# Kernel tuning notes

Measured on AMD Instinct MI355X. Metric: run time of the kernel, lower is better.

## Reference

```python
"""Hybrid streaming encoder: one inference step of DEPTH layers for two request groups that share the same weights.

Per layer (parallel-branch mixer with learned per-channel sigmoid merge gates):
  n  = RMSNorm(x)
  z  = n @ w_in          (one combined projection; columns split into HGRN2 q|f|i|g, conv B|C|h, merge gates zA|zB)
  oA = HGRN2(q, f, i) * silu(g)          (gated linear recurrence with state expansion, per-token causal)
  oB = B * conv3_causal(C * h)           (short gated depthwise convolution)
  x  = x + (sig(zA) * (oA @ w_branch_a) + sig(zB) * (oB @ w_branch_b)) @ w_out
  x  = x + SwiGLU(RMSNorm(x))
  x  = x + sigmoid(RMSNorm(x) @ w_ple_gate) * (p[layer] @ w_ple)
final RMSNorm.

Inputs:
  x_prompt (BATCH, SEQ, D_MODEL), x_sample (DEC_BATCH, DEC_SEQ, D_MODEL)
  p_prompt (DEPTH, BATCH, SEQ, PLE_DIM), p_sample (DEPTH, DEC_BATCH, DEC_SEQ, PLE_DIM)
  state_hgrn (DEPTH, DEC_BATCH, HG_HEADS, HG_DK, HG_DV)   carried HGRN2 matrix state
  state_conv (DEPTH, DEC_BATCH, CONV_W-1, CONV_DIM)       last CONV_W-1 conv input rows
  weights (see setup_inputs)
Returns the tuple:
  y_prompt (BATCH, SEQ, D_MODEL), y_sample (DEC_BATCH, DEC_SEQ, D_MODEL),
  new_hgrn_prompt (DEPTH, BATCH, HG_HEADS, HG_DK, HG_DV), new_conv_prompt (DEPTH, BATCH, CONV_W-1, CONV_DIM),
  new_hgrn_sample (DEPTH, DEC_BATCH, HG_HEADS, HG_DK, HG_DV), new_conv_sample (DEPTH, DEC_BATCH, CONV_W-1, CONV_DIM)
"""
import jax, jax.numpy as jnp
from jax import lax

D_MODEL = 1024
BATCH = 4
SEQ = 4096
DEPTH = 1
DEC_BATCH = 16
DEC_SEQ = 64

CHUNK = 64
HG_HEADS = 8
HG_DK = 128
HG_DV = D_MODEL // HG_HEADS
HG_F = HG_HEADS * HG_DK
HG_V = HG_HEADS * HG_DV
CONV_DIM = 1024
CONV_W = 3
D_FF = ((8 * D_MODEL // 3 + 255) // 256) * 256
PLE_DIM = 256
EPS = 1e-6
IN_SPLITS = (HG_F, 2 * HG_F, 2 * HG_F + HG_V, 2 * HG_F + 2 * HG_V,
             2 * HG_F + 2 * HG_V + CONV_DIM, 2 * HG_F + 2 * HG_V + 2 * CONV_DIM,
             2 * HG_F + 2 * HG_V + 3 * CONV_DIM, 2 * HG_F + 2 * HG_V + 3 * CONV_DIM + D_MODEL)
IN_COLS = 2 * HG_F + 2 * HG_V + 3 * CONV_DIM + 2 * D_MODEL


def rmsnorm(x, g):
    xf = x.astype(jnp.float32)
    y = xf * lax.rsqrt(jnp.mean(xf * xf, axis=-1, keepdims=True) + EPS)
    return (y * g.astype(jnp.float32)).astype(x.dtype)


def hgrn_block(S, q, k, v, logf):
    c = q.shape[2]
    bcum = jnp.cumsum(logf, axis=2)
    causal = jnp.tril(jnp.ones((c, c), dtype=bool))[None, None, :, :, None]
    diff = bcum[:, :, :, None, :] - bcum[:, :, None, :, :]
    decay = jnp.exp(jnp.where(causal, diff, -jnp.inf))
    scores = jnp.einsum('bhtk,bhtsk,bhsk->bhts', q, decay, k)
    o = (jnp.einsum('bhts,bhsv->bhtv', scores, v)
         + jnp.einsum('bhtk,bhkv->bhtv', q * jnp.exp(bcum), S))
    blast = bcum[:, :, -1:, :]
    S_new = (jnp.exp(blast[:, :, 0, :])[..., None] * S
             + jnp.einsum('bhsk,bhsv->bhkv', k * jnp.exp(blast - bcum), v))
    return S_new, o


def hgrn2(q_raw, f_raw, i_raw, g_raw, lb, S0, g_norm):
    b, t, _ = q_raw.shape
    c = min(CHUNK, t)
    n = t // c

    def blocks(a, d):
        return a.astype(jnp.float32).reshape(b, n, c, HG_HEADS, d).transpose(1, 0, 3, 2, 4)

    fz = f_raw.astype(jnp.float32)
    logf = jnp.log(lb + (1.0 - lb) * jax.nn.sigmoid(fz))
    k = (1.0 - lb) * jax.nn.sigmoid(-fz)
    q = jax.nn.silu(q_raw.astype(jnp.float32)) * HG_DK ** -0.5
    xs = (blocks(q, HG_DK), blocks(k, HG_DK), blocks(i_raw, HG_DV), blocks(logf, HG_DK))

    def step(S, blk):
        return hgrn_block(S, *blk)

    S_fin, o = lax.scan(step, S0.astype(jnp.float32), xs)
    o = o.transpose(1, 0, 3, 2, 4).reshape(b, t, HG_HEADS, HG_DV)
    o = rmsnorm(o, g_norm).reshape(b, t, HG_V)
    return (o * jax.nn.silu(g_raw.astype(jnp.float32))).astype(q_raw.dtype), S_fin


def short_conv(u, buf, w):
    t = u.shape[1]
    full = jnp.concatenate([buf.astype(u.dtype), u], axis=1)
    y = w[0] * full[:, 0:t]
    for j in range(1, CONV_W):
        y = y + w[j] * full[:, j:j + t]
    return y, full[:, t:]


def layer(x, p, S0, buf, lb, norm_mix, w_in, conv_w, hg_norm, w_branch_a, w_branch_b,
          w_out, norm_ffn, w_gate_up, w_down, norm_ple, w_ple, w_ple_gate):
    n = rmsnorm(x, norm_mix)
    z = n @ w_in
    q_raw, f_raw, i_raw, g_raw, b_g, c_g, h_c, za, zb = jnp.split(z, IN_SPLITS, axis=-1)
    o_a, S_new = hgrn2(q_raw, f_raw, i_raw, g_raw, lb, S0, hg_norm)
    conv_out, buf_new = short_conv(c_g * h_c, buf, conv_w)
    o_b = b_g * conv_out
    mix = jax.nn.sigmoid(za) * (o_a @ w_branch_a) + jax.nn.sigmoid(zb) * (o_b @ w_branch_b)
    x = x + mix @ w_out
    gate, up = jnp.split(rmsnorm(x, norm_ffn) @ w_gate_up, 2, axis=-1)
    x = x + (jax.nn.silu(gate) * up) @ w_down
    x = x + jax.nn.sigmoid(rmsnorm(x, norm_ple) @ w_ple_gate) * (p @ w_ple)
    return x, S_new, buf_new


def setup_inputs(seed: int = 0) -> dict:
    key = jax.random.key(seed)
    ks = jax.random.split(key, 21)

    def nrm(k, shape, scale):
        return jax.random.normal(k, shape, jnp.float32) * scale

    return {
        'x_prompt': nrm(ks[0], (BATCH, SEQ, D_MODEL), 1.0),
        'x_sample': nrm(ks[1], (DEC_BATCH, DEC_SEQ, D_MODEL), 1.0),
        'p_prompt': nrm(ks[2], (DEPTH, BATCH, SEQ, PLE_DIM), 1.0),
        'p_sample': nrm(ks[3], (DEPTH, DEC_BATCH, DEC_SEQ, PLE_DIM), 1.0),
        'state_hgrn': nrm(ks[4], (DEPTH, DEC_BATCH, HG_HEADS, HG_DK, HG_DV), 0.5),
        'state_conv': nrm(ks[5], (DEPTH, DEC_BATCH, CONV_W - 1, CONV_DIM), 1.0),
        'lower_bounds': nrm(ks[6], (DEPTH + 1, HG_F), 1.0),
        'norm_mix': 1.0 + nrm(ks[7], (DEPTH, D_MODEL), 0.01),
        'w_in': nrm(ks[8], (DEPTH, D_MODEL, IN_COLS), D_MODEL ** -0.5),
        'conv_w': nrm(ks[9], (DEPTH, CONV_W, CONV_DIM), CONV_W ** -0.5),
        'hg_norm': 1.0 + nrm(ks[10], (DEPTH, HG_DV), 0.01),
        'w_branch_a': nrm(ks[11], (DEPTH, HG_V, D_MODEL), HG_V ** -0.5),
        'w_branch_b': nrm(ks[12], (DEPTH, CONV_DIM, D_MODEL), CONV_DIM ** -0.5),
        'w_out': nrm(ks[13], (DEPTH, D_MODEL, D_MODEL), D_MODEL ** -0.5),
        'norm_ffn': 1.0 + nrm(ks[14], (DEPTH, D_MODEL), 0.01),
        'w_gate_up': nrm(ks[15], (DEPTH, D_MODEL, 2 * D_FF), D_MODEL ** -0.5),
        'w_down': nrm(ks[16], (DEPTH, D_FF, D_MODEL), D_FF ** -0.5),
        'norm_ple': 1.0 + nrm(ks[17], (DEPTH, D_MODEL), 0.01),
        'w_ple': nrm(ks[18], (DEPTH, PLE_DIM, D_MODEL), PLE_DIM ** -0.5),
        'w_ple_gate': nrm(ks[19], (DEPTH, D_MODEL, D_MODEL), D_MODEL ** -0.5),
        'norm_final': 1.0 + nrm(ks[20], (D_MODEL,), 0.01),
    }


def reference(x_prompt, x_sample, p_prompt, p_sample, state_hgrn, state_conv, lower_bounds,
              norm_mix, w_in, conv_w, hg_norm, w_branch_a, w_branch_b, w_out, norm_ffn,
              w_gate_up, w_down, norm_ple, w_ple, w_ple_gate, norm_final):
    lb_all = jnp.cumsum(jax.nn.softmax(lower_bounds.astype(jnp.float32), axis=0), axis=0)
    b = x_prompt.shape[0]
    hp, hs = x_prompt, x_sample
    hgrn_p, conv_p, hgrn_s, conv_s = [], [], [], []
    for l in range(DEPTH):
        w = (lb_all[l], norm_mix[l], w_in[l], conv_w[l], hg_norm[l], w_branch_a[l], w_branch_b[l],
             w_out[l], norm_ffn[l], w_gate_up[l], w_down[l], norm_ple[l], w_ple[l], w_ple_gate[l])
        S0 = jnp.zeros((b, HG_HEADS, HG_DK, HG_DV), jnp.float32)
        buf0 = jnp.zeros((b, CONV_W - 1, CONV_DIM), x_prompt.dtype)
        hp, Sp, cp = layer(hp, p_prompt[l], S0, buf0, *w)
        hs, Ss, cs = layer(hs, p_sample[l], state_hgrn[l], state_conv[l], *w)
        hgrn_p.append(Sp.astype(state_hgrn.dtype))
        conv_p.append(cp.astype(state_conv.dtype))
        hgrn_s.append(Ss.astype(state_hgrn.dtype))
        conv_s.append(cs.astype(state_conv.dtype))
    y_prompt = rmsnorm(hp, norm_final)
    y_sample = rmsnorm(hs, norm_final)
    return (y_prompt, y_sample, jnp.stack(hgrn_p), jnp.stack(conv_p), jnp.stack(hgrn_s), jnp.stack(conv_s))
```

## Files before the change

### kernel.hip

```cpp
#include <hip/hip_runtime.h>
#include <hip/hip_cooperative_groups.h>
#include <cstdio>
namespace cg = cooperative_groups;

#define LAS __attribute__((address_space(3)))
typedef unsigned short bf16_t;
typedef short bf16x8 __attribute__((ext_vector_type(8)));
typedef short s16x4 __attribute__((ext_vector_type(4)));
typedef float f32x4 __attribute__((ext_vector_type(4)));
typedef unsigned u32x4 __attribute__((ext_vector_type(4)));
typedef unsigned u32x2 __attribute__((ext_vector_type(2)));
typedef _Float16 h16x8 __attribute__((ext_vector_type(8)));

constexpr int DM = 1024, MP = 16384, MS = 1024, MT = MP + MS;
constexpr int NIN = 9216, DFF = 2816, PLE = 256;
constexpr int NCHUNK = MT / 64, NITEM = NCHUNK * 8;
constexpr float EPS = 1e-6f;
constexpr size_t A1 = (size_t)MT * DM * 2;

constexpr size_t WS_S0 = 0, WS_S1 = A1, WS_S2 = 2 * A1, WS_S3 = 3 * A1, WS_S4 = 4 * A1, WS_S5 = 5 * A1, WS_S6 = 6 * A1, WS_TAIL = 7 * A1;
constexpr size_t M_RSS = WS_S6;
constexpr size_t M_DK = WS_S6 + 524288;
constexpr size_t M_LB = WS_S6 + 1572864;
constexpr size_t M_BTA = WS_S6 + 2097152, M_BTB = M_BTA + 2097152, M_BTO = M_BTB + 2097152, M_BTPG = M_BTO + 2097152;
constexpr size_t M_BTGU = M_BTPG + 2097152, M_BTD = M_BTGU + (size_t)2 * DFF * DM * 2, M_BTPLE = M_BTD + (size_t)DM * DFF * 2;
constexpr size_t M_BAR = M_BTPLE + (size_t)DM * PLE * 2;
static_assert(M_BAR + 16384 <= WS_TAIL, "misc slot overflow");
constexpr size_t WS_NEED = WS_TAIL + (size_t)NIN * DM * 2;

constexpr size_t O_HP = (size_t)MT * DM, O_CP = O_HP + 4 * 8 * 128 * 128, O_HS = O_CP + 4 * 2 * 1024, O_CS = O_HS + (size_t)16 * 8 * 128 * 128;

constexpr int LDS_BYTES = 155648;

struct Params {
    const float *x_prompt, *x_sample, *p_prompt, *p_sample, *state_hgrn, *state_conv, *lower_bounds, *norm_mix, *w_in, *conv_w, *hg_norm,
        *w_a, *w_b, *w_out, *norm_ffn, *w_gu, *w_down, *norm_ple, *w_ple, *w_pg, *norm_final;
    float* out; unsigned char* ws;
};

__device__ __forceinline__ unsigned pk2(float lo, float hi) { unsigned r; asm("v_cvt_pk_bf16_f32 %0, %1, %2" : "=v"(r) : "v"(lo), "v"(hi)); return r; }
__device__ __forceinline__ float bflo(unsigned u) { return __uint_as_float(u << 16); }
__device__ __forceinline__ float bfhi(unsigned u) { return __uint_as_float(u & 0xffff0000u); }
__device__ __forceinline__ float sigm(float z) { return __builtin_amdgcn_rcpf(1.0f + __expf(-z)); }
__device__ __forceinline__ float wave_sum(float v) {
#pragma unroll
    for (int o = 1; o < 64; o <<= 1) v += __shfl_xor(v, o);
    return v;
}
__device__ __forceinline__ void unpack8(const u32x4 w, float (&f)[8]) {
    f[0] = bflo(w.x); f[1] = bfhi(w.x); f[2] = bflo(w.y); f[3] = bfhi(w.y); f[4] = bflo(w.z); f[5] = bfhi(w.z); f[6] = bflo(w.w); f[7] = bfhi(w.w);
}
__device__ __forceinline__ u32x4 pack8(const float (&f)[8]) { u32x4 w; w.x = pk2(f[0], f[1]); w.y = pk2(f[2], f[3]); w.z = pk2(f[4], f[5]); w.w = pk2(f[6], f[7]); return w; }

constexpr int BM = 256, BK = 64, HALF = 128, HTB = HALF * BK * 2, NXCD = 8, WGM = 8;
__device__ __forceinline__ int lds_byte(int r, int c) { const int st = (r >> 4) * 2 + (c >> 5), rr = r & 15, cc = c & 31, ob = rr * 64 + cc * 2; return st * 1024 + (ob ^ (((ob >> 9) & 1) << 5)); }
__device__ __forceinline__ void stage_rc(int b, int& R, int& C) { const int st = b / 1024, sb = b % 1024, swz = sb ^ (((sb >> 9) & 1) << 5); R = (st >> 1) * 16 + swz / 64; C = (st & 1) * 32 + (swz % 64) / 2; }
__device__ __forceinline__ int perm32(int rho) { const int n = rho >> 4, i = rho & 15; return 8 * (i >> 2) + 4 * n + (i & 3); }

struct Unit { const char* A; const char* B; int pm, pn, part; };

struct SchedTiles {
    const char* A; const char* B; size_t tstep; int nM, nN, pn0, G, c;
    __device__ __forceinline__ bool next(int i, Unit& u) const {
        const int nwg = nM * nN; const long L = (long)i * G + c; if (L >= nwg) return false;
        int wgid = (int)L; { const int q = nwg / NXCD, r = nwg % NXCD, xcd = wgid % NXCD, off = wgid / NXCD; wgid = (xcd < r ? xcd * (q + 1) : r * (q + 1) + (xcd - r) * q) + off; }
        const int nig = WGM * nN, gid = wgid / nig, fm = gid * WGM, gsz = (nM - fm) < WGM ? (nM - fm) : WGM;
        u.pm = fm + ((wgid % nig) % gsz); u.pn = pn0 + (wgid % nig) / gsz; u.part = 1;
        u.A = A + (size_t)u.pm * tstep; u.B = B + (size_t)u.pn * tstep; return true;
    }
};
struct SchedBranch {
    const char *A0, *B0, *A1p, *B1; size_t tstep; int nM, nN, G, c;
    __device__ __forceinline__ bool next(int i, Unit& u) const {
        const int t = (i >> 1) * G + c; if (t >= nM * nN) return false;
        u.part = i & 1; u.pm = t / nN; u.pn = t % nN;
        u.A = (u.part ? A1p : A0) + (size_t)u.pm * tstep; u.B = (u.part ? B1 : B0) + (size_t)u.pn * tstep; return true;
    }
};

typedef f32x4 Acc[2][2][4][2];

template <class Epi, class Sched>
__device__ __forceinline__ void gemm_phase(LAS unsigned char* lds, const int K, const Sched& S, const Epi& E) {
    const int tid = threadIdx.x, wid = __builtin_amdgcn_readfirstlane(tid >> 6), lane = tid & 63, wr = wid >> 2, wc = wid & 3, fr = lane & 15, fq = lane >> 4;
    const int nt = K / BK;
    unsigned voffA[2], voffB[2];
#pragma unroll
    for (int i = 0; i < 2; ++i) { int R, C; stage_rc(tid * 16 + i * 8192, R, C); const int Rb = (R & ~31) + perm32(R & 31);
        voffA[i] = (unsigned)(R * K + C) * 2u; voffB[i] = (unsigned)(Rb * K + C) * 2u; }
    const size_t kstep = (size_t)(BK * 2);
    const size_t hstep = (size_t)HALF * K * 2;
    const unsigned ldsw = (unsigned)wid * 1024u;
    const int aoff = lds_byte(wr * 64 + fr, fq * 8), boff = lds_byte(wc * 32 + fr, fq * 8);
#define PG8_SA(b, h) (((b) * 2 + (h)) * HTB)
#define PG8_SB(b, h) ((4 + (b) * 2 + (h)) * HTB)
#define PG8_STAGE(bufoff, gbase, voff) do { _Pragma("unroll") for (int _i = 0; _i < 2; ++_i) \
        __builtin_amdgcn_global_load_lds((const unsigned*)((const char*)(gbase) + (voff)[_i]), (LAS unsigned*)(lds + (bufoff) + ldsw + _i * 8192), 16, 0, 0); } while (0)
#define PG8_LDA(dst, b, h) do { _Pragma("unroll") for (int m = 0; m < 4; ++m) _Pragma("unroll") for (int k = 0; k < 2; ++k) dst[m][k] = *(const LAS bf16x8*)(lds + PG8_SA(b, h) + aoff + m * 2048 + k * 1024); } while (0)
#define PG8_LDB(dst, b, h) do { _Pragma("unroll") for (int n = 0; n < 2; ++n) _Pragma("unroll") for (int k = 0; k < 2; ++k) dst[n][k] = *(const LAS bf16x8*)(lds + PG8_SB(b, h) + boff + n * 2048 + k * 1024); } while (0)
#define PG8_MMA(ai, bj, At, Bt) do { __builtin_amdgcn_s_setprio(1); _Pragma("unroll") for (int m = 0; m < 4; ++m) _Pragma("unroll") for (int n = 0; n < 2; ++n) _Pragma("unroll") for (int k = 0; k < 2; ++k) \
        acc[ai][bj][m][n] = __builtin_amdgcn_mfma_f32_16x16x32_bf16(Bt[n][k], At[m][k], acc[ai][bj][m][n], 0, 0, 0); __builtin_amdgcn_s_setprio(0); } while (0)
#define PG8_WAIT_V(n) asm volatile("s_waitcnt vmcnt(" #n ")" ::: "memory")
#define PG8_WAIT_L(n) asm volatile("s_waitcnt lgkmcnt(" #n ")" ::: "memory")
#define PG8_BAR __builtin_amdgcn_s_barrier()
#define PG8_SCHED __builtin_amdgcn_sched_barrier(0)
    Unit cur, nxt; int ui = 0;
    if (!S.next(0, cur)) return;
    Acc acc;
#pragma unroll
    for (int a = 0; a < 2; ++a)
#pragma unroll
        for (int b = 0; b < 2; ++b)
#pragma unroll
            for (int m = 0; m < 4; ++m)
#pragma unroll
                for (int n = 0; n < 2; ++n) acc[a][b][m][n] = (f32x4){0.f, 0.f, 0.f, 0.f};
    bf16x8 At[4][2], B0[2][2], B1[2][2];
    const char* cA = cur.A; const char* cB = cur.B;
    PG8_STAGE(PG8_SB(0, 0), cB, voffB); PG8_STAGE(PG8_SA(0, 0), cA, voffA); PG8_STAGE(PG8_SB(0, 1), cB + hstep, voffB); PG8_STAGE(PG8_SA(0, 1), cA + hstep, voffA);
    if (wr == 1) PG8_BAR;
    PG8_WAIT_V(4); PG8_BAR;
    PG8_STAGE(PG8_SB(1, 0), cB + kstep, voffB); PG8_STAGE(PG8_SA(1, 0), cA + kstep, voffA); PG8_STAGE(PG8_SB(1, 1), cB + hstep + kstep, voffB);
    PG8_WAIT_V(6); PG8_BAR;
    for (;;) {
        const bool has_next = S.next(ui + 1, nxt);
        const char* nA = has_next ? nxt.A : cA; const char* nB = has_next ? nxt.B : cB;
        for (int t = 0; t < nt; t += 2) {
            const bool last = (t == nt - 2);
            const char* a1 = cA + (size_t)(t + 1) * kstep;
            const char* a2 = last ? nA : cA + (size_t)(t + 2) * kstep; const char* b2 = last ? nB : cB + (size_t)(t + 2) * kstep;
            const char* a3 = a2 + kstep; const char* b3 = b2 + kstep;
            PG8_LDB(B0, 0, 0); PG8_SCHED; PG8_LDA(At, 0, 0); PG8_STAGE(PG8_SA(1, 1), a1 + hstep, voffA);
            PG8_WAIT_L(8); PG8_BAR; PG8_WAIT_L(0); PG8_MMA(0, 0, At, B0); PG8_BAR; PG8_SCHED;
            PG8_LDB(B1, 0, 1); PG8_STAGE(PG8_SB(0, 0), b2, voffB);
            PG8_BAR; PG8_WAIT_L(0); PG8_MMA(0, 1, At, B1); PG8_BAR;
            PG8_LDA(At, 0, 1); PG8_STAGE(PG8_SA(0, 0), a2, voffA);
            PG8_BAR; PG8_WAIT_L(0); PG8_MMA(1, 0, At, B0); PG8_BAR; PG8_SCHED;
            PG8_STAGE(PG8_SB(0, 1), b2 + hstep, voffB);
            PG8_WAIT_V(6); PG8_BAR; PG8_MMA(1, 1, At, B1); PG8_BAR;
            PG8_LDB(B0, 1, 0); PG8_SCHED; PG8_LDA(At, 1, 0); PG8_STAGE(PG8_SA(0, 1), a2 + hstep, voffA);
            PG8_WAIT_L(8); PG8_BAR; PG8_WAIT_L(0); PG8_MMA(0, 0, At, B0); PG8_BAR; PG8_SCHED;
            PG8_LDB(B1, 1, 1); PG8_STAGE(PG8_SB(1, 0), b3, voffB);
            PG8_BAR; PG8_WAIT_L(0); PG8_MMA(0, 1, At, B1); PG8_BAR;
            PG8_LDA(At, 1, 1); PG8_STAGE(PG8_SA(1, 0), a3, voffA);
            PG8_BAR; PG8_WAIT_L(0); PG8_MMA(1, 0, At, B0); PG8_BAR; PG8_SCHED;
            PG8_STAGE(PG8_SB(1, 1), b3 + hstep, voffB);
            PG8_WAIT_V(6); PG8_BAR; PG8_MMA(1, 1, At, B1); PG8_BAR;
        }
        const bool keep = E(acc, cur, wr, wc, fr, fq);
        if (!has_next) break;
        if (!keep) {
#pragma unroll
            for (int a = 0; a < 2; ++a)
#pragma unroll
                for (int b = 0; b < 2; ++b)
#pragma unroll
                    for (int m = 0; m < 4; ++m)
#pragma unroll
                        for (int n = 0; n < 2; ++n) acc[a][b][m][n] = (f32x4){0.f, 0.f, 0.f, 0.f};
        }
        cur = nxt; cA = nA; cB = nB; ++ui;
    }
    PG8_WAIT_V(0);
    if (wr == 0) PG8_BAR;
    PG8_BAR;
#undef PG8_SA
#undef PG8_SB
#undef PG8_STAGE
#undef PG8_LDA
#undef PG8_LDB
#undef PG8_MMA
#undef PG8_WAIT_V
#undef PG8_WAIT_L
#undef PG8_BAR
#undef PG8_SCHED
}

#define EPI_ROWS for (int ai = 0; ai < 2; ++ai) _Pragma("unroll") for (int m = 0; m < 4; ++m)
#define EPI_ROW (u.pm * 256 + ai * 128 + wr * 64 + m * 16 + fr)
#define EPI_COLT(bj) ((bj) * 128 + wc * 32 + 8 * fq)

struct Epi1 {
    const float* rss0; const float* lbv; unsigned char* ws; unsigned char* outb;
    template <int ACT> __device__ __forceinline__ void body(const Acc& acc, const Unit& u, int wr, int wc, int fr, int fq, unsigned char* base, int scol, float scale) const {
#pragma unroll
        EPI_ROWS { const int row = EPI_ROW; const float rs = rsqrtf(rss0[row] * (1.0f / DM) + EPS);
#pragma unroll
            for (int bj = 0; bj < 2; ++bj) { const int col = scol + EPI_COLT(bj); float v[8];
#pragma unroll
                for (int j = 0; j < 4; ++j) { v[j] = acc[ai][bj][m][0][j] * rs; v[4 + j] = acc[ai][bj][m][1][j] * rs; }
                if (ACT == 0) {
#pragma unroll
                    for (int j = 0; j < 8; ++j) v[j] = v[j] * sigm(v[j]) * scale;
                } else if (ACT == 1) {
                    const f32x4 l0 = *(const f32x4*)(lbv + col), l1 = *(const f32x4*)(lbv + col + 4);
                    const float lb[8] = {l0[0], l0[1], l0[2], l0[3], l1[0], l1[1], l1[2], l1[3]};
                    h16x8 hv;
#pragma unroll
                    for (int j = 0; j < 8; ++j) hv[j] = (_Float16)__logf(lb[j] + (1.0f - lb[j]) * sigm(v[j]));
                    *(h16x8*)(base + ((size_t)row * DM + col) * 2) = hv; continue;
                } else if (ACT == 3) {
#pragma unroll
                    for (int j = 0; j < 8; ++j) v[j] = sigm(v[j]);
                }
                *(u32x4*)(base + ((size_t)row * DM + col) * 2) = pack8(v); } }
    }
    __device__ __forceinline__ bool operator()(Acc& acc, const Unit& u, int wr, int wc, int fr, int fq) const {
        const int sec = u.pn >> 2, scol = (u.pn & 3) * 256;
        unsigned char* base = sec == 0 ? outb : sec == 1 ? ws + WS_S1 : sec == 2 ? ws + WS_S2 : sec == 3 ? outb + A1 : sec == 4 ? ws + WS_S3 : sec == 5 ? ws + WS_S4 : sec == 6 ? ws + WS_S5 : sec == 7 ? ws + WS_S1 : ws + WS_S2;
        if (sec == 0) body<0>(acc, u, wr, wc, fr, fq, base, scol, 0.08838834764831845f);
        else if (sec == 1) body<1>(acc, u, wr, wc, fr, fq, base, scol, 1.f);
        else if (sec == 3) body<0>(acc, u, wr, wc, fr, fq, base, scol, 1.f);
        else if (sec >= 7) body<3>(acc, u, wr, wc, fr, fq, base, scol, 1.f);
        else body<2>(acc, u, wr, wc, fr, fq, base, scol, 1.f);
        return false;
    }
};

struct EpiBr {
    const unsigned char* SA; const unsigned char* SB; unsigned char* MIX;
    __device__ __forceinline__ bool operator()(Acc& acc, const Unit& u, int wr, int wc, int fr, int fq) const {
#pragma unroll
        EPI_ROWS { const int row = EPI_ROW;
#pragma unroll
            for (int bj = 0; bj < 2; ++bj) { const size_t e = ((size_t)row * DM + u.pn * 256 + EPI_COLT(bj)) * 2;
                float sb[8]; unpack8(*(const u32x4*)(SB + e), sb);
                if (u.part == 0) { float sa[8]; unpack8(*(const u32x4*)(SA + e), sa);
#pragma unroll
                    for (int j = 0; j < 4; ++j) { acc[ai][bj][m][0][j] *= sa[j] * __builtin_amdgcn_rcpf(sb[j]); acc[ai][bj][m][1][j] *= sa[4 + j] * __builtin_amdgcn_rcpf(sb[4 + j]); }
                } else { float v[8];
#pragma unroll
                    for (int j = 0; j < 4; ++j) { v[j] = acc[ai][bj][m][0][j] * sb[j]; v[4 + j] = acc[ai][bj][m][1][j] * sb[4 + j]; }
                    *(u32x4*)(MIX + e) = pack8(v); } } }
        return u.part == 0;
    }
};

struct EpiRes {
    const float* xi_p; const float* xi_s; float* xo; unsigned char* xob; float* rss;
    __device__ __forceinline__ bool operator()(Acc& acc, const Unit& u, int wr, int wc, int fr, int fq) const {
#pragma unroll
        EPI_ROWS { const int row = EPI_ROW; float part = 0.f;
            const float* xr = row < MP ? xi_p + (size_t)row * DM : xi_s + (size_t)(row - MP) * DM;
#pragma unroll
            for (int bj = 0; bj < 2; ++bj) { const int col = u.pn * 256 + EPI_COLT(bj);
                const f32x4 x0 = *(const f32x4*)(xr + col), x1 = *(const f32x4*)(xr + col + 4);
                const f32x4 y0 = x0 + acc[ai][bj][m][0], y1 = x1 + acc[ai][bj][m][1];
                *(f32x4*)(xo + (size_t)row * DM + col) = y0; *(f32x4*)(xo + (size_t)row * DM + col + 4) = y1;
                float v[8] = {y0[0], y0[1], y0[2], y0[3], y1[0], y1[1], y1[2], y1[3]};
#pragma unroll
                for (int j = 0; j < 8; ++j) part += v[j] * v[j];
                *(u32x4*)(xob + ((size_t)row * DM + col) * 2) = pack8(v); }
            part += __shfl_xor(part, 16); part += __shfl_xor(part, 32);
            if (fq == 0) atomicAdd(rss + row, part); }
        return false;
    }
};

struct EpiGU {
    const float* rss; unsigned char* H;
    __device__ __forceinline__ bool operator()(Acc& acc, const Unit& u, int wr, int wc, int fr, int fq) const {
#pragma unroll
        EPI_ROWS { const int row = EPI_ROW; const float rs = rsqrtf(rss[row] * (1.0f / DM) + EPS); float v[8];
#pragma unroll
            for (int j = 0; j < 4; ++j) { const float g0 = acc[ai][0][m][0][j] * rs, g1 = acc[ai][0][m][1][j] * rs;
                v[j] = g0 * sigm(g0) * (acc[ai][1][m][0][j] * rs); v[4 + j] = g1 * sigm(g1) * (acc[ai][1][m][1][j] * rs); }
            *(u32x4*)(H + ((size_t)row * DFF + u.pn * 128 + wc * 32 + 8 * fq) * 2) = pack8(v); }
        return false;
    }
};

struct EpiF32 {
    float* C;
    __device__ __forceinline__ bool operator()(Acc& acc, const Unit& u, int wr, int wc, int fr, int fq) const {
#pragma unroll
        EPI_ROWS { const int row = EPI_ROW;
#pragma unroll
            for (int bj = 0; bj < 2; ++bj) { float* d = C + (size_t)row * DM + u.pn * 256 + EPI_COLT(bj); *(f32x4*)d = acc[ai][bj][m][0]; *(f32x4*)(d + 4) = acc[ai][bj][m][1]; } }
        return false;
    }
};

struct EpiPG {
    const float* rss2; const float* x2; float* uo; float* rss3;
    __device__ __forceinline__ bool operator()(Acc& acc, const Unit& u, int wr, int wc, int fr, int fq) const {
#pragma unroll
        EPI_ROWS { const int row = EPI_ROW; const float rs = rsqrtf(rss2[row] * (1.0f / DM) + EPS); float part = 0.f;
#pragma unroll
            for (int bj = 0; bj < 2; ++bj) { const size_t e = (size_t)row * DM + u.pn * 256 + EPI_COLT(bj);
#pragma unroll
                for (int n = 0; n < 2; ++n) { const f32x4 xx = *(const f32x4*)(x2 + e + 4 * n), uu = *(const f32x4*)(uo + e + 4 * n); f32x4 y;
#pragma unroll
                    for (int j = 0; j < 4; ++j) { y[j] = xx[j] + sigm(acc[ai][bj][m][n][j] * rs) * uu[j]; part += y[j] * y[j]; }
                    *(f32x4*)(uo + e + 4 * n) = y; } }
            part += __shfl_xor(part, 16); part += __shfl_xor(part, 32);
            if (fq == 0) atomicAdd(rss3 + row, part); }
        return false;
    }
};

__device__ __forceinline__ void transpose_item(const float* W, int K, int N, int k0, int srccol0, const float* gain, bf16_t* WT, int dstrow0, LAS float* scr, int lane) {
#pragma unroll 8
    for (int i = 0; i < 32; ++i) { const int kk = 2 * i + (lane >> 5); float w = W[(size_t)(k0 + kk) * N + srccol0 + (lane & 31)]; if (gain) w *= gain[k0 + kk]; scr[kk * 33 + (lane & 31)] = w; }
    asm volatile("s_waitcnt lgkmcnt(0)" ::: "memory");
    const int c = lane & 7;
#pragma unroll
    for (int j = 0; j < 4; ++j) { const int n = (lane >> 3) + 8 * j; const LAS float* s = scr + (8 * c) * 33 + n;
        u32x4 o; o.x = pk2(s[0 * 33], s[1 * 33]); o.y = pk2(s[2 * 33], s[3 * 33]); o.z = pk2(s[4 * 33], s[5 * 33]); o.w = pk2(s[6 * 33], s[7 * 33]);
        *(u32x4*)(WT + (size_t)(dstrow0 + n) * K + k0 + 8 * c) = o; }
    asm volatile("s_waitcnt lgkmcnt(0)" ::: "memory");
}

__device__ __forceinline__ void phase_prep(const Params& p, LAS unsigned char* lds) {
    const int tid = threadIdx.x, wave = tid >> 6, lane = tid & 63;
    const int gw = blockIdx.x * 8 + wave, NGW = gridDim.x * 8;
    unsigned char* ws = p.ws;
    float* rss = (float*)(ws + M_RSS);
    for (int row = gw; row < MT; row += NGW) {
        const float* xr = row < MP ? p.x_prompt + (size_t)row * DM : p.x_sample + (size_t)(row - MP) * DM;
        f32x4 v[4]; float s = 0.f;
#pragma unroll
        for (int j = 0; j < 4; ++j) { v[j] = *(const f32x4*)(xr + 4 * lane + 256 * j); s += (v[j][0] * v[j][0] + v[j][1] * v[j][1]) + (v[j][2] * v[j][2] + v[j][3] * v[j][3]); }
        s = wave_sum(s);
        bf16_t* xb = (bf16_t*)(ws + WS_S0) + (size_t)row * DM;
#pragma unroll
        for (int j = 0; j < 4; ++j) { u32x2 o; o.x = pk2(v[j][0], v[j][1]); o.y = pk2(v[j][2], v[j][3]); *(u32x2*)(xb + 4 * lane + 256 * j) = o; }
        if (lane == 0) { rss[row] = s; rss[MT + row] = 0.f; rss[2 * MT + row] = 0.f; rss[3 * MT + row] = 0.f; }
    }
    if (blockIdx.x == 0) { float* lbv = (float*)(ws + M_LB); for (int c = tid; c < 1024; c += 512) lbv[c] = 1.0f / (1.0f + __expf(p.lower_bounds[1024 + c] - p.lower_bounds[c])); }
    LAS float* scr = (LAS float*)(lds + wave * 8448);
    constexpr int I_IN = 16 * (NIN / 32), I_SQ = 16 * 32, I_GU = 16 * (2 * DFF / 32), I_D = (DFF / 64) * 32, I_PLE = (PLE / 64) * 32;
    constexpr int NIT = I_IN + 4 * I_SQ + I_GU + I_D + I_PLE;
    for (int it = gw; it < NIT; it += NGW) {
        int r = it;
        if (r < I_IN) { const int nb = r % (NIN / 32), kb = r / (NIN / 32); transpose_item(p.w_in, DM, NIN, kb * 64, nb * 32, p.norm_mix, (bf16_t*)(ws + WS_TAIL), nb * 32, scr, lane); continue; } r -= I_IN;
        if (r < 4 * I_SQ) { const int w = r / I_SQ, q = r % I_SQ, nb = q % 32, kb = q / 32;
            const float* W = w == 0 ? p.w_a : w == 1 ? p.w_b : w == 2 ? p.w_out : p.w_pg; const float* g = w == 3 ? p.norm_ple : nullptr;
            bf16_t* D = (bf16_t*)(ws + (w == 0 ? M_BTA : w == 1 ? M_BTB : w == 2 ? M_BTO : M_BTPG));
            transpose_item(W, DM, DM, kb * 64, nb * 32, g, D, nb * 32, scr, lane); continue; } r -= 4 * I_SQ;
        if (r < I_GU) { const int nb = r % (2 * DFF / 32), kb = r / (2 * DFF / 32); const int n0 = nb * 32, pn = n0 >> 8, bj = (n0 >> 7) & 1, j0 = n0 & 127;
            transpose_item(p.w_gu, DM, 2 * DFF, kb * 64, bj * DFF + pn * 128 + j0, p.norm_ffn, (bf16_t*)(ws + M_BTGU), n0, scr, lane); continue; } r -= I_GU;
        if (r < I_D) { const int nb = r % 32, kb = r / 32; transpose_item(p.w_down, DFF, DM, kb * 64, nb * 32, nullptr, (bf16_t*)(ws + M_BTD), nb * 32, scr, lane); continue; } r -= I_D;
        { const int nb = r % 32, kb = r / 32; transpose_item(p.w_ple, PLE, DM, kb * 64, nb * 32, nullptr, (bf16_t*)(ws + M_BTPLE), nb * 32, scr, lane); }
    }
}

__device__ __forceinline__ void phase_pconv(const Params& p) {
    const size_t n4 = (size_t)MT * PLE / 4;
    u32x2* dst = (u32x2*)(p.ws + WS_TAIL);
    for (size_t i = (size_t)blockIdx.x * 512 + threadIdx.x; i < n4; i += (size_t)gridDim.x * 512) {
        const size_t e = i * 4; const float* src = e < (size_t)MP * PLE ? p.p_prompt + e : p.p_sample + (e - (size_t)MP * PLE);
        const f32x4 v = *(const f32x4*)src; u32x2 o; o.x = pk2(v[0], v[1]); o.y = pk2(v[2], v[3]); dst[i] = o;
    }
}

__device__ __forceinline__ void phase_conv(const Params& p) {
    unsigned char* ws = p.ws;
    unsigned char* Bg = ws + WS_S3; const unsigned char* Cg = ws + WS_S4; const unsigned char* Hc = ws + WS_S5;
    const int ntask = (MT / 8) * 128;
    for (int task = blockIdx.x * 512 + threadIdx.x; task < ntask; task += gridDim.x * 512) {
        const int run = task >> 7, c0 = (task & 127) * 8, t0 = run * 8;
        const bool prm = t0 < MP; const int tl = prm ? (t0 & 4095) : ((t0 - MP) & 63), T = prm ? 4096 : 64, sq = prm ? (t0 >> 12) : ((t0 - MP) >> 6);
        float w0[8], w1[8], w2[8], u1[8], u2[8];
#pragma unroll
        for (int j = 0; j < 8; ++j) { w0[j] = p.conv_w[c0 + j]; w1[j] = p.conv_w[1024 + c0 + j]; w2[j] = p.conv_w[2048 + c0 + j]; }
        if (tl == 0) {
            if (prm) {
#pragma unroll
                for (int j = 0; j < 8; ++j) { u1[j] = 0.f; u2[j] = 0.f; }
            } else {
#pragma unroll
                for (int j = 0; j < 8; ++j) { u2[j] = p.state_conv[(size_t)(sq * 2 + 0) * 1024 + c0 + j]; u1[j] = p.state_conv[(size_t)(sq * 2 + 1) * 1024 + c0 + j]; }
            }
        } else {
            float a[8], b[8];
            size_t e = ((size_t)(t0 - 1) * DM + c0) * 2; unpack8(*(const u32x4*)(Cg + e), a); unpack8(*(const u32x4*)(Hc + e), b);
#pragma unroll
            for (int j = 0; j < 8; ++j) u1[j] = a[j] * b[j];
            e = ((size_t)(t0 - 2) * DM + c0) * 2; unpack8(*(const u32x4*)(Cg + e), a); unpack8(*(const u32x4*)(Hc + e), b);
#pragma unroll
            for (int j = 0; j < 8; ++j) u2[j] = a[j] * b[j];
        }
#pragma unroll
        for (int r = 0; r < 8; ++r) {
            const size_t e = ((size_t)(t0 + r) * DM + c0) * 2; float a[8], b[8], g[8], u0[8], y[8];
            unpack8(*(const u32x4*)(Cg + e), a); unpack8(*(const u32x4*)(Hc + e), b); unpack8(*(const u32x4*)(Bg + e), g);
#pragma unroll
            for (int j = 0; j < 8; ++j) { u0[j] = a[j] * b[j]; y[j] = g[j] * (w0[j] * u2[j] + w1[j] * u1[j] + w2[j] * u0[j]); u2[j] = u1[j]; u1[j] = u0[j]; }
            *(u32x4*)(Bg + e) = pack8(y);
            const int tt = tl + r;
            if (tt >= T - 2) { float* o = p.out + (prm ? O_CP : O_CS) + (size_t)(sq * 2 + (tt - (T - 2))) * 1024 + c0;
                *(f32x4*)o = (f32x4){u0[0], u0[1], u0[2], u0[3]}; *(f32x4*)(o + 4) = (f32x4){u0[4], u0[5], u0[6], u0[7]}; }
        }
    }
}

constexpr int L_BC = 0;
constexpr int L_QH = 32768;
constexpr int L_QT = L_QH + 17408;
constexpr int L_KH = L_QT + 17408;
constexpr int L_VV = L_KH + 17408;
constexpr int L_PP = L_VV + 17408;
constexpr int L_SM = L_PP + 9216;
constexpr int L_O = L_SM + 3072;
static_assert(L_O + 64 * 132 * 4 <= LDS_BYTES - 16, "LDS");

__device__ __forceinline__ bf16x8 tr_frag(const LAS bf16_t* base, int stride, int s0, int v0, int lane) {
    const int fq = lane >> 4, i = lane & 15, q = i >> 2, pp = i & 3;
    const LAS bf16_t* a = base + (s0 + fq * 8 + q) * stride + v0 + 4 * pp;
    const s16x4 lo = __builtin_amdgcn_ds_read_tr16_b64_v4i16((LAS s16x4*)a);
    const s16x4 hi = __builtin_amdgcn_ds_read_tr16_b64_v4i16((LAS s16x4*)(a + 4 * stride));
    return (bf16x8){lo[0], lo[1], lo[2], lo[3], hi[0], hi[1], hi[2], hi[3]};
}

__device__ __forceinline__ void hg_load(const Params& p, LAS unsigned char* lds, int row0, int h) {
    const int tid = threadIdx.x;
    const unsigned char* LOGF = p.ws + WS_S1; const unsigned char* V = p.ws + WS_S2;
    LAS float* BC = (LAS float*)(lds + L_BC); LAS bf16_t* VV = (LAS bf16_t*)(lds + L_VV);
#pragma unroll
    for (int i = 0; i < 2; ++i) { const int v = tid + 512 * i, t = v >> 4, c8 = (v & 15) * 8; const size_t e = ((size_t)(row0 + t) * DM + h * 128 + c8) * 2;
        const h16x8 lf = *(const h16x8*)(LOGF + e); const u32x4 vv = *(const u32x4*)(V + e);
        *(LAS f32x4*)(BC + t * 128 + c8) = (f32x4){(float)lf[0], (float)lf[1], (float)lf[2], (float)lf[3]};
        *(LAS f32x4*)(BC + t * 128 + c8 + 4) = (f32x4){(float)lf[4], (float)lf[5], (float)lf[6], (float)lf[7]};
        *(LAS u32x4*)(VV + t * 136 + c8) = vv; }
}

__device__ __forceinline__ void phase_U(const Params& p, LAS unsigned char* lds) {
    const int tid = threadIdx.x, wave = tid >> 6, lane = tid & 63, fr = lane & 15, fq = lane >> 4;
    LAS float* BC = (LAS float*)(lds + L_BC); LAS bf16_t* KT = (LAS bf16_t*)(lds + L_KH); LAS bf16_t* VV = (LAS bf16_t*)(lds + L_VV);
    LAS float* segtot = (LAS float*)(lds + L_SM); LAS float* dkv = segtot + 640;
    bf16_t* UT = (bf16_t*)(p.ws + WS_S4); float* DK = (float*)(p.ws + M_DK);
    for (int it = blockIdx.x; it < NITEM; it += gridDim.x) {
        const int ci = it >> 3, h = it & 7, row0 = ci * 64;
        hg_load(p, lds, row0, h);
        __syncthreads();
        const int ch = tid & 127, seg = tid >> 7;
        float kk[16], bl[16]; float run = 0.f;
#pragma unroll
        for (int j = 0; j < 16; ++j) { const float lf = BC[(seg * 16 + j) * 128 + ch]; kk[j] = 1.0f - __expf(lf); run += lf; bl[j] = run; }
        segtot[seg * 128 + ch] = run;
        __syncthreads();
        const float s0 = segtot[ch], s1 = segtot[128 + ch], s2 = segtot[256 + ch], s3 = segtot[384 + ch];
        const float blast = (s0 + s1) + (s2 + s3);
        const float off = seg == 0 ? 0.f : seg == 1 ? s0 : seg == 2 ? s0 + s1 : s0 + s1 + s2;
        float kv[16];
#pragma unroll
        for (int j = 0; j < 16; ++j) kv[j] = kk[j] * __expf(blast - (off + bl[j]));
        u32x4 w0, w1; w0.x = pk2(kv[0], kv[1]); w0.y = pk2(kv[2], kv[3]); w0.z = pk2(kv[4], kv[5]); w0.w = pk2(kv[6], kv[7]);
        w1.x = pk2(kv[8], kv[9]); w1.y = pk2(kv[10], kv[11]); w1.z = pk2(kv[12], kv[13]); w1.w = pk2(kv[14], kv[15]);
        *(LAS u32x4*)(KT + ch * 72 + seg * 16) = w0; *(LAS u32x4*)(KT + ch * 72 + seg * 16 + 8) = w1;
        if (seg == 0) { const float dk = __expf(blast); dkv[ch] = dk; if (ci < 256) DK[(size_t)it * 128 + ch] = dk; }
        __syncthreads();
        const int kb = wave;
        bf16x8 a[2];
#pragma unroll
        for (int ss = 0; ss < 2; ++ss) a[ss] = *(const LAS bf16x8*)(KT + (kb * 16 + fr) * 72 + ss * 32 + fq * 8);
        const int k4 = kb * 16 + fq * 4;
        const f32x4 dk4 = *(const LAS f32x4*)(dkv + k4);
#pragma unroll
        for (int vb = 0; vb < 8; ++vb) {
            f32x4 acc = (f32x4){0.f, 0.f, 0.f, 0.f};
#pragma unroll
            for (int ss = 0; ss < 2; ++ss) { const bf16x8 b = tr_frag(VV, 136, ss * 32, vb * 16, lane); acc = __builtin_amdgcn_mfma_f32_16x16x32_bf16(a[ss], b, acc, 0, 0, 0); }
            const int v = vb * 16 + fr;
            bf16_t* ut = UT + (size_t)it * 16384 + v * 128 + k4;
            if (ci < 256) { u32x2 o; o.x = pk2(acc[0], acc[1]); o.y = pk2(acc[2], acc[3]); *(u32x2*)ut = o; }
            else { const int sb = ci - 256; const size_t sbase = ((size_t)(sb * 8 + h) * 128 + k4) * 128 + v; float s[4];
#pragma unroll
                for (int j = 0; j < 4; ++j) { s[j] = p.state_hgrn[sbase + (size_t)j * 128]; p.out[O_HS + sbase + (size_t)j * 128] = dk4[j] * s[j] + acc[j]; }
                u32x2 o; o.x = pk2(s[0], s[1]); o.y = pk2(s[2], s[3]); *(u32x2*)ut = o; }
        }
        __syncthreads();
    }
}

__device__ __forceinline__ void phase_scan(const Params& p) {
    bf16_t* UT = (bf16_t*)(p.ws + WS_S4); const float* DK = (const float*)(p.ws + M_DK);
    for (int gid = blockIdx.x * 512 + threadIdx.x; gid < 32 * 4096; gid += gridDim.x * 512) {
        const int e4 = gid & 4095, bh = gid >> 12, b = bh >> 3, h = bh & 7, v = e4 >> 5, k4 = (e4 & 31) * 4;
        f32x4 S = (f32x4){0.f, 0.f, 0.f, 0.f};
        for (int c0 = 0; c0 < 64; c0 += 8) {
            u32x2 uu[8]; f32x4 dd[8];
#pragma unroll
            for (int i = 0; i < 8; ++i) { const size_t it = (size_t)((b * 64 + c0 + i) * 8 + h); uu[i] = *(const u32x2*)(UT + it * 16384 + e4 * 4); dd[i] = *(const f32x4*)(DK + it * 128 + k4); }
#pragma unroll
            for (int i = 0; i < 8; ++i) { const size_t it = (size_t)((b * 64 + c0 + i) * 8 + h);
                u32x2 o; o.x = pk2(S[0], S[1]); o.y = pk2(S[2], S[3]); *(u32x2*)(UT + it * 16384 + e4 * 4) = o;
                S[0] = dd[i][0] * S[0] + bflo(uu[i].x); S[1] = dd[i][1] * S[1] + bfhi(uu[i].x); S[2] = dd[i][2] * S[2] + bflo(uu[i].y); S[3] = dd[i][3] * S[3] + bfhi(uu[i].y); }
        }
        float* o = p.out + O_HP + ((size_t)(b * 8 + h) * 128 + k4) * 128 + v;
#pragma unroll
        for (int j = 0; j < 4; ++j) o[(size_t)j * 128] = S[j];
    }
}

__device__ __forceinline__ void phase_O(const Params& p, LAS unsigned char* lds) {
    const int tid = threadIdx.x, wave = tid >> 6, lane = tid & 63, fr = lane & 15, fq = lane >> 4;
    LAS float* BC = (LAS float*)(lds + L_BC); LAS bf16_t* QH = (LAS bf16_t*)(lds + L_QH); LAS bf16_t* QT = (LAS bf16_t*)(lds + L_QT);
    LAS bf16_t* KH = (LAS bf16_t*)(lds + L_KH); LAS bf16_t* VV = (LAS bf16_t*)(lds + L_VV); LAS bf16_t* PP = (LAS bf16_t*)(lds + L_PP);
    LAS float* segtot = (LAS float*)(lds + L_SM); LAS float* rvec = segtot + 512; LAS float* OO = (LAS float*)(lds + L_O);
    const bf16_t* ST = (const bf16_t*)(p.ws + WS_S4);
    unsigned char* Q = (unsigned char*)p.out; const unsigned char* G = (const unsigned char*)p.out + A1;
    for (int it = blockIdx.x; it < NITEM; it += gridDim.x) {
        const int ci = it >> 3, h = it & 7, row0 = ci * 64;
        hg_load(p, lds, row0, h);
        __syncthreads();
        { const int ch = tid & 127, seg = tid >> 7;
            float kk[16], bl[16]; float run = 0.f;
#pragma unroll
            for (int j = 0; j < 16; ++j) { const float lf = BC[(seg * 16 + j) * 128 + ch]; kk[j] = 1.0f - __expf(lf); run += lf; bl[j] = run; }
            segtot[seg * 128 + ch] = run;
            __syncthreads();
            const float s0 = segtot[ch], s1 = segtot[128 + ch], s2 = segtot[256 + ch];
            const float r = s0 + s1;
            const float off = seg == 0 ? 0.f : seg == 1 ? s0 : seg == 2 ? s0 + s1 : s0 + s1 + s2;
#pragma unroll
            for (int j = 0; j < 16; ++j) { const float bc = off + bl[j]; const int t = seg * 16 + j; BC[t * 128 + ch] = bc;
                const float kv = kk[j] * __expf(fminf(r - bc, 80.f)); KH[t * 136 + ch] = (bf16_t)(pk2(kv, 0.f) & 0xffffu); }
            if (seg == 0) rvec[ch] = r;
        }
        __syncthreads();
#pragma unroll
        for (int i = 0; i < 2; ++i) { const int v = tid + 512 * i, t = v >> 4, c8 = (v & 15) * 8; float q[8], qh[8], qt[8];
            unpack8(*(const u32x4*)(Q + ((size_t)(row0 + t) * DM + h * 128 + c8) * 2), q);
#pragma unroll
            for (int j = 0; j < 8; ++j) { const float bc = BC[t * 128 + c8 + j]; qh[j] = q[j] * __expf(fmaxf(bc - rvec[c8 + j], -80.f)); qt[j] = q[j] * __expf(bc); }
            *(LAS u32x4*)(QH + t * 136 + c8) = pack8(qh); *(LAS u32x4*)(QT + t * 136 + c8) = pack8(qt); }
        __syncthreads();
        const int tb = wave >> 1;
#pragma unroll
        for (int sbi = 0; sbi < 2; ++sbi) { const int sb = (wave & 1) * 2 + sbi; f32x4 acc = (f32x4){0.f, 0.f, 0.f, 0.f};
            if (sb <= tb) {
#pragma unroll
                for (int k = 0; k < 4; ++k) { const bf16x8 a = *(const LAS bf16x8*)(QH + (tb * 16 + fr) * 136 + k * 32 + fq * 8), b = *(const LAS bf16x8*)(KH + (sb * 16 + fr) * 136 + k * 32 + fq * 8);
                    acc = __builtin_amdgcn_mfma_f32_16x16x32_bf16(b, a, acc, 0, 0, 0); }
#pragma unroll
                for (int j = 0; j < 4; ++j) acc[j] = (sb * 16 + fq * 4 + j <= tb * 16 + fr) ? acc[j] : 0.f;
            }
            u32x2 o; o.x = pk2(acc[0], acc[1]); o.y = pk2(acc[2], acc[3]); *(LAS u32x2*)(PP + (tb * 16 + fr) * 72 + sb * 16 + fq * 4) = o; }
        __syncthreads();
        { bf16x8 pa[2], qa[4];
#pragma unroll
            for (int ss = 0; ss < 2; ++ss) pa[ss] = *(const LAS bf16x8*)(PP + (tb * 16 + fr) * 72 + ss * 32 + fq * 8);
#pragma unroll
            for (int k = 0; k < 4; ++k) qa[k] = *(const LAS bf16x8*)(QT + (tb * 16 + fr) * 136 + k * 32 + fq * 8);
#pragma unroll
            for (int vi = 0; vi < 4; ++vi) { const int vb = (wave & 1) * 4 + vi; f32x4 acc = (f32x4){0.f, 0.f, 0.f, 0.f};
                bf16x8 sf[4];
#pragma unroll
                for (int k = 0; k < 4; ++k) sf[k] = *(const bf16x8*)(ST + (size_t)it * 16384 + (vb * 16 + fr) * 128 + k * 32 + fq * 8);
#pragma unroll
                for (int ss = 0; ss < 2; ++ss) { const bf16x8 vf = tr_frag(VV, 136, ss * 32, vb * 16, lane); acc = __builtin_amdgcn_mfma_f32_16x16x32_bf16(vf, pa[ss], acc, 0, 0, 0); }
#pragma unroll
                for (int k = 0; k < 4; ++k) acc = __builtin_amdgcn_mfma_f32_16x16x32_bf16(sf[k], qa[k], acc, 0, 0, 0);
                *(LAS f32x4*)(OO + (tb * 16 + fr) * 132 + vb * 16 + fq * 4) = acc; }
        }
        __syncthreads();
        { const int t = tid >> 3, part = tid & 7; float o[16]; float ss = 0.f;
#pragma unroll
            for (int j = 0; j < 4; ++j) { const f32x4 x = *(const LAS f32x4*)(OO + t * 132 + part * 16 + 4 * j); o[4 * j] = x[0]; o[4 * j + 1] = x[1]; o[4 * j + 2] = x[2]; o[4 * j + 3] = x[3]; ss += (x[0] * x[0] + x[1] * x[1]) + (x[2] * x[2] + x[3] * x[3]); }
            ss += __shfl_xor(ss, 1); ss += __shfl_xor(ss, 2); ss += __shfl_xor(ss, 4);
            const float rstd = rsqrtf(ss * (1.0f / 128.f) + EPS);
            const size_t e = ((size_t)(row0 + t) * DM + h * 128 + part * 16) * 2;
#pragma unroll
            for (int hh = 0; hh < 2; ++hh) { float g[8], y[8]; unpack8(*(const u32x4*)(G + e + hh * 16), g);
#pragma unroll
                for (int j = 0; j < 8; ++j) y[j] = o[hh * 8 + j] * rstd * p.hg_norm[part * 16 + hh * 8 + j] * g[j];
                *(u32x4*)(Q + e + hh * 16) = pack8(y); }
        }
        __syncthreads();
    }
}

__device__ __forceinline__ void phase_final(const Params& p) {
    const int wave = threadIdx.x >> 6, lane = threadIdx.x & 63; const float* rss3 = (const float*)(p.ws + M_RSS) + 3 * MT;
    for (int row = blockIdx.x * 8 + wave; row < MT; row += gridDim.x * 8) {
        const float rs = rsqrtf(rss3[row] * (1.0f / DM) + EPS); float* y = p.out + (size_t)row * DM;
#pragma unroll
        for (int j = 0; j < 4; ++j) { f32x4 v = *(f32x4*)(y + 4 * lane + 256 * j); const f32x4 g = *(const f32x4*)(p.norm_final + 4 * lane + 256 * j);
            v[0] *= rs * g[0]; v[1] *= rs * g[1]; v[2] *= rs * g[2]; v[3] *= rs * g[3]; *(f32x4*)(y + 4 * lane + 256 * j) = v; }
    }
}

#define XB_TMO      128
#define XB_XCNT(j)  (256  + 64 * (j))
#define XB_XSUB(j)  (1280 + 64 * (j))
#define XB_XGEN(j)  (2304 + 64 * (j))
#define XB_TOP      3328
#define XB_TOPGEN   3392
#define XCD_BAR_WORDS 3456
#define XB_SPIN_CAP (1u << 18)
__device__ __forceinline__ unsigned xb_ld(unsigned* p)              { return __hip_atomic_load(p, __ATOMIC_RELAXED, __HIP_MEMORY_SCOPE_AGENT); }
__device__ __forceinline__ unsigned xb_add(unsigned* p, unsigned v) { return __hip_atomic_fetch_add(p, v, __ATOMIC_RELAXED, __HIP_MEMORY_SCOPE_AGENT); }
__device__ __forceinline__ unsigned xb_xcc_id() { return (unsigned)__builtin_amdgcn_s_getreg((3 << 11) | 20) & 0xFu; }
#define XB_SPIN(cond, bar) do { unsigned _sp = 0; while (cond) { __builtin_amdgcn_s_sleep(1); \
    if ((++_sp & 255u) == 0u) { if (xb_ld(&(bar)[XB_TMO])) break; if (_sp > XB_SPIN_CAP) { atomicAdd(&(bar)[XB_TMO], 1u); break; } } } } while (0)
struct XcdBarrier { unsigned* bar; unsigned x; volatile LAS unsigned* st; };
__device__ __forceinline__ XcdBarrier xcd_barrier_post(unsigned* bar, volatile LAS unsigned* st) {
    XcdBarrier b; b.bar = bar; b.x = xb_xcc_id(); b.st = st;
    if (threadIdx.x == 0) (void)xb_add(&bar[XB_XCNT(b.x)], 1u);
    return b;
}
__device__ __forceinline__ void xcd_barrier_complete(unsigned* bar, unsigned x, unsigned& nloc, unsigned& nx) {
    const unsigned G = gridDim.x * gridDim.y * gridDim.z;
    unsigned sum, cnt, mine, sp = 0u;
    for (;;) {
        sum = 0u; cnt = 0u; mine = 0u;
#pragma unroll
        for (unsigned j = 0; j < 16; ++j) { const unsigned c = xb_ld(&bar[XB_XCNT(j)]); sum += c; cnt += (c > 0u) ? 1u : 0u; mine = (j == x) ? c : mine; }
        if (sum == G) break;
        __builtin_amdgcn_s_sleep(1);
        if ((++sp & 255u) == 0u) { if (xb_ld(&bar[XB_TMO])) break; if (sp > XB_SPIN_CAP) { atomicAdd(&bar[XB_TMO], 1u); break; } }
    }
    nloc = mine > 0u ? mine : 1u; nx = cnt > 0u ? cnt : 1u;
}
__device__ __forceinline__ void xcd_barrier(const XcdBarrier& b) {
    asm volatile("s_waitcnt vmcnt(0)" ::: "memory");
    __syncthreads();
    if (threadIdx.x == 0) {
        unsigned* bar = b.bar;
        __builtin_amdgcn_s_waitcnt(0);
        unsigned nloc = b.st[0], nx = b.st[1];
        if (nloc == 0u) { xcd_barrier_complete(bar, b.x, nloc, nx); b.st[0] = nloc; b.st[1] = nx; }
        const unsigned old = xb_add(&bar[XB_XSUB(b.x)], 1u);
        const unsigned gen = old / nloc;
        if (old + 1u == (gen + 1u) * nloc) {
            __builtin_amdgcn_fence(__ATOMIC_RELEASE, "agent");
            asm volatile("s_waitcnt vmcnt(0)" ::: "memory");
            const unsigned og = xb_add(&bar[XB_TOP], 1u);
            const unsigned tg = og / nx;
            if (og + 1u == (tg + 1u) * nx) xb_add(&bar[XB_TOPGEN], 1u);
            else XB_SPIN(xb_ld(&bar[XB_TOPGEN]) == tg, bar);
            __builtin_amdgcn_fence(__ATOMIC_ACQUIRE, "agent");
            xb_add(&bar[XB_XGEN(b.x)], 1u);
            asm volatile("s_waitcnt vmcnt(0)" ::: "memory");
        } else {
            XB_SPIN(xb_ld(&bar[XB_XGEN(b.x)]) == gen, bar);
            __builtin_amdgcn_fence(__ATOMIC_ACQUIRE, "agent");
            asm volatile("s_waitcnt vmcnt(0)" ::: "memory");
        }
    }
    __syncthreads();
}

__global__ void __launch_bounds__(512, 2) hgrn2_shortconv_fwd(Params p) {
    extern __shared__ __attribute__((aligned(16))) unsigned char smem[];
    LAS unsigned char* lds = (LAS unsigned char*)smem;
    cg::grid_group grid = cg::this_grid();
    unsigned char* ws = p.ws; unsigned char* outb = (unsigned char*)p.out;
    float* rss = (float*)(ws + M_RSS);
    const int G = gridDim.x, c = blockIdx.x;
    const size_t ts1024 = (size_t)256 * 1024 * 2;

    volatile LAS unsigned* xbw = (volatile LAS unsigned*)(lds + LDS_BYTES - 16);
    if (threadIdx.x == 0) { xbw[0] = 0u; xbw[1] = 0u; xbw[2] = 0u; xbw[3] = 0u; }
    __syncthreads();
    const XcdBarrier xb = xcd_barrier_post((unsigned*)(ws + M_BAR), xbw);
    if (p.ws == nullptr) grid.sync();
    phase_prep(p, lds);
    xcd_barrier(xb);
    {
        SchedTiles S{(const char*)(ws + WS_S0), (const char*)(ws + WS_TAIL), ts1024, MT / 256, 28, 0, G, c};
        Epi1 E{rss, (const float*)(ws + M_LB), ws, outb};
        gemm_phase(lds, 1024, S, E);
    }
    xcd_barrier(xb);
    phase_conv(p);
    xcd_barrier(xb);
    phase_U(p, lds);
    xcd_barrier(xb);
    phase_scan(p);
    xcd_barrier(xb);
    phase_O(p, lds);
    xcd_barrier(xb);
    {
        SchedTiles S{(const char*)(ws + WS_S0), (const char*)(ws + WS_TAIL), ts1024, MT / 256, 8, 28, G, c};
        Epi1 E{rss, (const float*)(ws + M_LB), ws, outb};
        gemm_phase(lds, 1024, S, E);
    }
    xcd_barrier(xb);
    phase_pconv(p);
    {
        SchedBranch S{(const char*)outb, (const char*)(ws + M_BTA), (const char*)(ws + WS_S3), (const char*)(ws + M_BTB), ts1024, MT / 256, 4, G, c};
        EpiBr E{ws + WS_S1, ws + WS_S2, ws + WS_S5};
        gemm_phase(lds, 1024, S, E);
    }
    xcd_barrier(xb);
    {
        SchedTiles S{(const char*)(ws + WS_S5), (const char*)(ws + M_BTO), ts1024, MT / 256, 4, 0, G, c};
        EpiRes E{p.x_prompt, p.x_sample, (float*)(ws + WS_S0), ws + WS_S2, rss + MT};
        gemm_phase(lds, 1024, S, E);
    }
    xcd_barrier(xb);
    {
        SchedTiles S{(const char*)(ws + WS_S2), (const char*)(ws + M_BTGU), ts1024, MT / 256, 22, 0, G, c};
        EpiGU E{rss + MT, ws + WS_S3};
        gemm_phase(lds, 1024, S, E);
    }
    xcd_barrier(xb);
    {
        SchedTiles S{(const char*)(ws + WS_S3), (const char*)(ws + M_BTD), (size_t)256 * DFF * 2, MT / 256, 4, 0, G, c};
        EpiRes E{(const float*)(ws + WS_S0), (const float*)(ws + WS_S0) + (size_t)MP * DM, (float*)(ws + WS_S0), ws + WS_S2, rss + 2 * MT};
        gemm_phase(lds, DFF, S, E);
    }
    {
        SchedTiles S{(const char*)(ws + WS_TAIL), (const char*)(ws + M_BTPLE), (size_t)256 * PLE * 2, MT / 256, 4, 0, G, c};
        EpiF32 E{p.out};
        gemm_phase(lds, PLE, S, E);
    }
    xcd_barrier(xb);
    {
        SchedTiles S{(const char*)(ws + WS_S2), (const char*)(ws + M_BTPG), ts1024, MT / 256, 4, 0, G, c};
        EpiPG E{rss + 2 * MT, (const float*)(ws + WS_S0), p.out, rss + 3 * MT};
        gemm_phase(lds, 1024, S, E);
    }
    xcd_barrier(xb);
    phase_final(p);
}

extern "C" void kernel_launch(void* const* d_in, const int* in_sizes, int n_in, void* d_out, int out_size, void* d_ws, size_t ws_size, hipStream_t stream) {
    static int grid_blocks = 0;
    if (grid_blocks == 0) {
        if (n_in != 21 || ws_size < WS_NEED) { fprintf(stderr, "kernel_launch: unexpected n_in %d / ws_size %zu (need %zu)\n", n_in, ws_size, (size_t)WS_NEED); grid_blocks = -1; return; }
        int dev = 0, cus = 0, per_cu = 0;
        hipGetDevice(&dev);
        hipDeviceGetAttribute(&cus, hipDeviceAttributeMultiprocessorCount, dev);
        if (hipFuncSetAttribute((const void*)hgrn2_shortconv_fwd, hipFuncAttributeMaxDynamicSharedMemorySize, LDS_BYTES) != hipSuccess) { fprintf(stderr, "kernel_launch: hipFuncSetAttribute failed\n"); grid_blocks = -1; return; }
        if (hipOccupancyMaxActiveBlocksPerMultiprocessor(&per_cu, (const void*)hgrn2_shortconv_fwd, 512, LDS_BYTES) != hipSuccess || per_cu < 1) { fprintf(stderr, "kernel_launch: occupancy query gave %d\n", per_cu); per_cu = 1; }
        (void)hipGetLastError();
        grid_blocks = cus * per_cu;
    }
    if (grid_blocks < 0) return;
    if (hipMemsetAsync((unsigned char*)d_ws + M_BAR, 0, 16384, stream) != hipSuccess) { fprintf(stderr, "kernel_launch: memset failed\n"); return; }
    Params p{};
    const float** f = (const float**)&p;
    for (int i = 0; i < 21; ++i) f[i] = (const float*)d_in[i];
    p.out = (float*)d_out; p.ws = (unsigned char*)d_ws;
    void* args[] = {&p};
    hipError_t e = hipLaunchCooperativeKernel((const void*)hgrn2_shortconv_fwd, dim3(grid_blocks), dim3(512), args, LDS_BYTES, stream);
    if (e != hipSuccess) fprintf(stderr, "cooperative launch failed: %s (grid %d)\n", hipGetErrorString(e), grid_blocks);
}
```

Baseline: 1.477 ms.

## Merge GEMM phases into dependency-counted tile streams with XCD-aware tile mapping

Result: faster. 1.308 ms (-11.4%).

```diff
diff --git a/kernel.hip b/kernel.hip
--- a/kernel.hip
+++ b/kernel.hip
@@ -4,6 +4,9 @@
 namespace cg = cooperative_groups;
 
 #define LAS __attribute__((address_space(3)))
+#ifndef SEG_MERGE
+#define SEG_MERGE 1
+#endif
 typedef unsigned short bf16_t;
 typedef short bf16x8 __attribute__((ext_vector_type(8)));
 typedef short s16x4 __attribute__((ext_vector_type(4)));
@@ -25,7 +28,9 @@
 constexpr size_t M_BTA = WS_S6 + 2097152, M_BTB = M_BTA + 2097152, M_BTO = M_BTB + 2097152, M_BTPG = M_BTO + 2097152;
 constexpr size_t M_BTGU = M_BTPG + 2097152, M_BTD = M_BTGU + (size_t)2 * DFF * DM * 2, M_BTPLE = M_BTD + (size_t)DM * DFF * 2;
 constexpr size_t M_BAR = M_BTPLE + (size_t)DM * PLE * 2;
-static_assert(M_BAR + 16384 <= WS_TAIL, "misc slot overflow");
+constexpr size_t M_CNT = M_BAR + 16384;
+constexpr size_t CTL_BYTES = 16384 + (size_t)6 * 68 * 256;
+static_assert(M_BAR + CTL_BYTES <= WS_TAIL, "misc slot overflow");
 constexpr size_t WS_NEED = WS_TAIL + (size_t)NIN * DM * 2;
 
 constexpr size_t O_HP = (size_t)MT * DM, O_CP = O_HP + 4 * 8 * 128 * 128, O_HS = O_CP + 4 * 2 * 1024, O_CS = O_HS + (size_t)16 * 8 * 128 * 128;
@@ -38,10 +43,18 @@
     float* out; unsigned char* ws;
 };
 
-__device__ __forceinline__ unsigned pk2(float lo, float hi) { unsigned r; asm("v_cvt_pk_bf16_f32 %0, %1, %2" : "=v"(r) : "v"(lo), "v"(hi)); return r; }
+__device__ __forceinline__ int opaque_tid() { int t = threadIdx.x; asm volatile("" : "+v"(t)); return t; }
+typedef float f32x2_ __attribute__((ext_vector_type(2)));
+typedef __bf16 bf16x2_ __attribute__((ext_vector_type(2)));
+__device__ __forceinline__ unsigned pk2(float lo, float hi) { return __builtin_bit_cast(unsigned, __builtin_convertvector((f32x2_){lo, hi}, bf16x2_)); }
 __device__ __forceinline__ float bflo(unsigned u) { return __uint_as_float(u << 16); }
 __device__ __forceinline__ float bfhi(unsigned u) { return __uint_as_float(u & 0xffff0000u); }
-__device__ __forceinline__ float sigm(float z) { return __builtin_amdgcn_rcpf(1.0f + __expf(-z)); }
+__device__ __forceinline__ float fexp(float x) { return __builtin_amdgcn_exp2f(x * 1.4426950408889634f); }
+__device__ __forceinline__ float flog(float x) { return __builtin_amdgcn_logf(x) * 0.6931471805599453f; }
+__device__ __forceinline__ float sigm(float z) { return __builtin_amdgcn_rcpf(1.0f + __builtin_amdgcn_exp2f(z * -1.4426950408889634f)); }
+typedef float f32x2 __attribute__((ext_vector_type(2)));
+__device__ __forceinline__ f32x2 sigm2(f32x2 acc, float rs_nl2e) { const f32x2 b = acc * rs_nl2e; f32x2 e; e.x = __builtin_amdgcn_exp2f(b.x); e.y = __builtin_amdgcn_exp2f(b.y);
+    const f32x2 d = e + 1.0f; f32x2 r; r.x = __builtin_amdgcn_rcpf(d.x); r.y = __builtin_amdgcn_rcpf(d.y); return r; }
 __device__ __forceinline__ float wave_sum(float v) {
 #pragma unroll
     for (int o = 1; o < 64; o <<= 1) v += __shfl_xor(v, o);
@@ -57,45 +70,216 @@
 __device__ __forceinline__ void stage_rc(int b, int& R, int& C) { const int st = b / 1024, sb = b % 1024, swz = sb ^ (((sb >> 9) & 1) << 5); R = (st >> 1) * 16 + swz / 64; C = (st & 1) * 32 + (swz % 64) / 2; }
 __device__ __forceinline__ int perm32(int rho) { const int n = rho >> 4, i = rho & 15; return 8 * (i >> 2) + 4 * n + (i & 3); }
 
-struct Unit { const char* A; const char* B; int pm, pn, part; };
-
-struct SchedTiles {
-    const char* A; const char* B; size_t tstep; int nM, nN, pn0, G, c;
-    __device__ __forceinline__ bool next(int i, Unit& u) const {
-        const int nwg = nM * nN; const long L = (long)i * G + c; if (L >= nwg) return false;
-        int wgid = (int)L; { const int q = nwg / NXCD, r = nwg % NXCD, xcd = wgid % NXCD, off = wgid / NXCD; wgid = (xcd < r ? xcd * (q + 1) : r * (q + 1) + (xcd - r) * q) + off; }
-        const int nig = WGM * nN, gid = wgid / nig, fm = gid * WGM, gsz = (nM - fm) < WGM ? (nM - fm) : WGM;
-        u.pm = fm + ((wgid % nig) % gsz); u.pn = pn0 + (wgid % nig) / gsz; u.part = 1;
-        u.A = A + (size_t)u.pm * tstep; u.B = B + (size_t)u.pn * tstep; return true;
+enum { T_IN = 0, T_BR = 1, T_OUT = 2, T_GU = 3, T_PLE = 4, T_DOWN = 5, T_PG = 6 };
+struct Unit { const char* A; const char* B; int pm, pn, part, type; };
+__device__ __forceinline__ int unit_K(int type) { return type == T_PLE ? PLE : type == T_DOWN ? DFF : 1024; }
+constexpr int CNT_STRIDE = 64;
+__device__ __forceinline__ unsigned* cnt_at(unsigned* cnt, int k, int pm) { return cnt + (size_t)(k * 68 + pm) * CNT_STRIDE; }
+constexpr size_t TS1024 = (size_t)256 * 1024 * 2;
+
+struct Stream {
+    unsigned char* ws; unsigned char* outb; int mode, G, pos, hi, pend, last_t;
+    __device__ __forceinline__ void branch(Unit& u, int t, int part) const {
+        const int q = t - 544; u.pm = q >> 2; u.pn = q & 3; u.part = part; u.type = T_BR;
+        u.A = (const char*)(part ? ws + WS_S3 : outb) + (size_t)u.pm * TS1024; u.B = (const char*)(ws + (part ? M_BTB : M_BTA)) + (size_t)u.pn * TS1024;
+    }
+    __device__ __forceinline__ bool next(Unit& u) {
+        if (mode == 0) {
+            constexpr int nN = 28, nM = MT / 256, nwg = nM * nN; if (pos >= hi) return false;
+            int wgid = pos; pos += G;
+            { const int q = nwg / NXCD, r = nwg % NXCD, xcd = wgid % NXCD, off = wgid / NXCD; wgid = (xcd < r ? xcd * (q + 1) : r * (q + 1) + (xcd - r) * q) + off; }
+            const int nig = WGM * nN, gid = wgid / nig, fm = gid * WGM, gsz = (nM - fm) < WGM ? (nM - fm) : WGM;
+            u.pm = fm + ((wgid % nig) % gsz); u.pn = (wgid % nig) / gsz; u.part = 1; u.type = T_IN;
+            u.A = (const char*)(ws + WS_S0) + (size_t)u.pm * TS1024; u.B = (const char*)(ws + WS_TAIL) + (size_t)u.pn * TS1024; return true;
+        }
+        if (mode == 1) {
+            if (pend) { pend = 0; branch(u, last_t, 1); return true; }
+            if (hi == 560) {
+                int pp = pos; pos += G; if (pp >= 384 && pp < 400) { pp = pos; pos += G; }
+                if (pp >= 560) return false;
+                const int t = pp < 384 ? pp : pp - 16;
+                u.pm = t >> 3; u.pn = 28 + (t & 7); u.part = 1; u.type = T_IN; u.A = (const char*)(ws + WS_S0) + (size_t)u.pm * TS1024; u.B = (const char*)(ws + WS_TAIL) + (size_t)u.pn * TS1024; return true;
+            }
+            const int t = pos; if (t >= hi) return false; pos += G;
+            if (t < 544) { u.pm = t >> 3; u.pn = 28 + (t & 7); u.part = 1; u.type = T_IN; u.A = (const char*)(ws + WS_S0) + (size_t)u.pm * TS1024; u.B = (const char*)(ws + WS_TAIL) + (size_t)u.pn * TS1024; return true; }
+            if (t < 816) { branch(u, t, 0); pend = 1; last_t = t; return true; }
+            const int q = t - 816; u.pm = q >> 2; u.pn = q & 3; u.part = 1; u.type = T_OUT; u.A = (const char*)(ws + WS_S1) + (size_t)u.pm * TS1024; u.B = (const char*)(ws + M_BTO) + (size_t)u.pn * TS1024; return true;
+        }
+        int pp = pos; pos += G;
+        while (pp < 1528 && ((pp >= 8 && pp < 24) || (pp >= 264 && pp < 280))) { pp = pos; pos += G; }
+        if (pp >= 2344) return false;
+        u.part = 1;
+        if (pp < 1528) { const int t = pp < 8 ? pp : (pp < 264 ? pp - 16 : pp - 32); u.pm = t / 22; u.pn = t % 22; u.type = T_GU; u.A = (const char*)(ws + WS_S3) + (size_t)u.pm * TS1024; u.B = (const char*)(ws + M_BTGU) + (size_t)u.pn * TS1024; return true; }
+        if (pp < 1800) { const int q = pp - 1528; u.pm = q >> 2; u.pn = q & 3; u.type = T_PLE; u.A = (const char*)(ws + WS_TAIL) + (size_t)u.pm * 256 * PLE * 2; u.B = (const char*)(ws + M_BTPLE) + (size_t)u.pn * 256 * PLE * 2; return true; }
+        if (pp < 2072) { const int q = pp - 1800; u.pm = q >> 2; u.pn = q & 3; u.type = T_DOWN; u.A = (const char*)(ws + WS_S0) + (size_t)u.pm * 256 * DFF * 2; u.B = (const char*)(ws + M_BTD) + (size_t)u.pn * 256 * DFF * 2; return true; }
+        const int q = pp - 2072; u.pm = q >> 2; u.pn = q & 3; u.type = T_PG; u.A = (const char*)(ws + WS_S3) + (size_t)u.pm * TS1024; u.B = (const char*)(ws + M_BTPG) + (size_t)u.pn * TS1024; return true;
     }
 };
-struct SchedBranch {
-    const char *A0, *B0, *A1p, *B1; size_t tstep; int nM, nN, G, c;
-    __device__ __forceinline__ bool next(int i, Unit& u) const {
-        const int t = (i >> 1) * G + c; if (t >= nM * nN) return false;
-        u.part = i & 1; u.pm = t / nN; u.pn = t % nN;
-        u.A = (u.part ? A1p : A0) + (size_t)u.pm * tstep; u.B = (u.part ? B1 : B0) + (size_t)u.pn * tstep; return true;
-    }
-};
 
 typedef f32x4 Acc[2][2][4][2];
 
-template <class Epi, class Sched>
-__device__ __forceinline__ void gemm_phase(LAS unsigned char* lds, const int K, const Sched& S, const Epi& E) {
-    const int tid = threadIdx.x, wid = __builtin_amdgcn_readfirstlane(tid >> 6), lane = tid & 63, wr = wid >> 2, wc = wid & 3, fr = lane & 15, fq = lane >> 4;
-    const int nt = K / BK;
-    unsigned voffA[2], voffB[2];
-#pragma unroll
-    for (int i = 0; i < 2; ++i) { int R, C; stage_rc(tid * 16 + i * 8192, R, C); const int Rb = (R & ~31) + perm32(R & 31);
-        voffA[i] = (unsigned)(R * K + C) * 2u; voffB[i] = (unsigned)(Rb * K + C) * 2u; }
+template <bool WT, bool FORCE = false> __device__ __forceinline__ void st16(void* ptr, u32x4 v) {
+    if (WT && !FORCE) asm volatile("global_store_dwordx4 %0, %1, off sc1\n\ts_nop 1" :: "v"(ptr), "v"(v) : "memory"); else *(u32x4*)ptr = v;
+}
+template <bool WT> __device__ __forceinline__ void st16f(void* ptr, f32x4 v) { st16<WT>(ptr, __builtin_bit_cast(u32x4, v)); }
+
+#define EPI_ROWS for (int ai = 0; ai < 2; ++ai) _Pragma("unroll") for (int m = 0; m < 4; ++m)
+#define EPI_ROW (u.pm * 256 + ai * 128 + wr * 64 + m * 16 + fr)
+#define EPI_COLT(bj) ((bj) * 128 + wc * 32 + 8 * fq)
+
+template <int ACT> __device__ __forceinline__ void epi_in_body(const Acc& acc, const Unit& u, int wr, int wc, int fr, int fq, const float* rss0, const float* lbv, unsigned char* base, int scol, float scale) {
+#pragma unroll
+    EPI_ROWS { const int row = EPI_ROW; const float rs = rsqrtf(rss0[row] * (1.0f / DM) + EPS);
+#pragma unroll
+        for (int bj = 0; bj < 2; ++bj) { const int col = scol + EPI_COLT(bj); float v[8];
+            if (ACT == 0 || ACT == 3) {
+                const float rsn = rs * -1.4426950408889634f, rss_ = rs * scale;
+#pragma unroll
+                for (int n = 0; n < 2; ++n)
+#pragma unroll
+                    for (int j = 0; j < 4; j += 2) { const f32x2 a2 = (f32x2){acc[ai][bj][m][n][j], acc[ai][bj][m][n][j + 1]}; const f32x2 r2 = sigm2(a2, rsn);
+                        const f32x2 o2 = ACT == 0 ? (a2 * rss_) * r2 : r2; v[4 * n + j] = o2.x; v[4 * n + j + 1] = o2.y; }
+                if (ACT == 3) { st16<true>(base + ((size_t)row * DM + col) * 2, pack8(v)); continue; }
+                *(u32x4*)(base + ((size_t)row * DM + col) * 2) = pack8(v); continue;
+            }
+#pragma unroll
+            for (int j = 0; j < 4; ++j) { v[j] = acc[ai][bj][m][0][j] * rs; v[4 + j] = acc[ai][bj][m][1][j] * rs; }
+            if (ACT == 1) {
+                const f32x4 l0 = *(const f32x4*)(lbv + col), l1 = *(const f32x4*)(lbv + col + 4);
+                const float lb[8] = {l0[0], l0[1], l0[2], l0[3], l1[0], l1[1], l1[2], l1[3]};
+                float lf[8];
+#pragma unroll
+                for (int j = 0; j < 8; ++j) { const float e = fexp(-v[j]); lf[j] = flog((1.0f + lb[j] * e) * __builtin_amdgcn_rcpf(1.0f + e)); }
+                u32x4 w;
+                w.x = __builtin_bit_cast(unsigned, __builtin_amdgcn_cvt_pkrtz(lf[0], lf[1])); w.y = __builtin_bit_cast(unsigned, __builtin_amdgcn_cvt_pkrtz(lf[2], lf[3]));
+                w.z = __builtin_bit_cast(unsigned, __builtin_amdgcn_cvt_pkrtz(lf[4], lf[5])); w.w = __builtin_bit_cast(unsigned, __builtin_amdgcn_cvt_pkrtz(lf[6], lf[7]));
+                *(u32x4*)(base + ((size_t)row * DM + col) * 2) = w; continue;
+            }
+            *(u32x4*)(base + ((size_t)row * DM + col) * 2) = pack8(v); } }
+}
+__device__ __forceinline__ void epi_in(const Acc& acc, const Unit& u, int wr, int wc, int fr, int fq, const Params& p) {
+    unsigned char* ws = p.ws; unsigned char* outb = (unsigned char*)p.out;
+    const float* rss0 = (const float*)(ws + M_RSS); const float* lbv = (const float*)(ws + M_LB);
+    const int sec = u.pn >> 2, scol = (u.pn & 3) * 256;
+    unsigned char* base = sec == 0 ? outb : sec == 1 ? ws + WS_S1 : sec == 2 ? ws + WS_S2 : sec == 3 ? outb + A1 : sec == 4 ? ws + WS_S3 : sec == 5 ? ws + WS_S4 : sec == 6 ? ws + WS_S5 : sec == 7 ? ws + WS_S1 : ws + WS_S2;
+    if (sec == 0) epi_in_body<0>(acc, u, wr, wc, fr, fq, rss0, lbv, base, scol, 0.08838834764831845f);
+    else if (sec == 1) epi_in_body<1>(acc, u, wr, wc, fr, fq, rss0, lbv, base, scol, 1.f);
+    else if (sec == 3) epi_in_body<0>(acc, u, wr, wc, fr, fq, rss0, lbv, base, scol, 1.f);
+    else if (sec >= 7) epi_in_body<3>(acc, u, wr, wc, fr, fq, rss0, lbv, base, scol, 1.f);
+    else epi_in_body<2>(acc, u, wr, wc, fr, fq, rss0, lbv, base, scol, 1.f);
+}
+__device__ __forceinline__ void epi_br(const Acc& acc, const Unit& u, int wr, int wc, int fr, int fq, const Params& p) {
+    unsigned char* SA = p.ws + WS_S1; const unsigned char* SB = p.ws + WS_S2; unsigned char* TT = (unsigned char*)p.out + A1;
+#pragma unroll
+    EPI_ROWS { const int row = EPI_ROW;
+#pragma unroll
+        for (int bj = 0; bj < 2; ++bj) { const size_t e = ((size_t)row * DM + u.pn * 256 + EPI_COLT(bj)) * 2; float g[8], v[8];
+            if (u.part == 0) { unpack8(*(const u32x4*)(SA + e), g);
+#pragma unroll
+                for (int j = 0; j < 4; ++j) { v[j] = acc[ai][bj][m][0][j] * g[j]; v[4 + j] = acc[ai][bj][m][1][j] * g[4 + j]; }
+            } else { unpack8(*(const u32x4*)(SB + e), g);
+                float t[8]; unpack8(*(const u32x4*)(TT + e), t);
+#pragma unroll
+                for (int j = 0; j < 4; ++j) { v[j] = t[j] + acc[ai][bj][m][0][j] * g[j]; v[4 + j] = t[4 + j] + acc[ai][bj][m][1][j] * g[4 + j]; }
+            }
+            if (u.part == 0) st16<true, true>(TT + e, pack8(v)); else st16<true>(SA + e, pack8(v)); } }
+}
+template <bool WT> __device__ __forceinline__ void epi_res(const Acc& acc, const Unit& u, int wr, int wc, int fr, int fq, const float* xi_p, const float* xi_s, float* xo, unsigned char* xob, float* rss) {
+#pragma unroll
+    EPI_ROWS { const int row = EPI_ROW; float part = 0.f;
+        const float* xr = row < MP ? xi_p + (size_t)row * DM : xi_s + (size_t)(row - MP) * DM;
+#pragma unroll
+        for (int bj = 0; bj < 2; ++bj) { const int col = u.pn * 256 + EPI_COLT(bj);
+            const f32x4 x0 = *(const f32x4*)(xr + col), x1 = *(const f32x4*)(xr + col + 4);
+            const f32x4 y0 = x0 + acc[ai][bj][m][0], y1 = x1 + acc[ai][bj][m][1];
+            st16f<WT>(xo + (size_t)row * DM + col, y0); st16f<WT>(xo + (size_t)row * DM + col + 4, y1);
+            float v[8] = {y0[0], y0[1], y0[2], y0[3], y1[0], y1[1], y1[2], y1[3]};
+#pragma unroll
+            for (int j = 0; j < 8; ++j) part += v[j] * v[j];
+            st16<WT>(xob + ((size_t)row * DM + col) * 2, pack8(v)); }
+        part += __shfl_xor(part, 16); part += __shfl_xor(part, 32);
+        if (fq == 0) atomicAdd(rss + row, part); }
+}
+__device__ __forceinline__ void epi_gu(const Acc& acc, const Unit& u, int wr, int wc, int fr, int fq, const float* rss, unsigned char* H) {
+#pragma unroll
+    EPI_ROWS { const int row = EPI_ROW; const float rs = rsqrtf(rss[row] * (1.0f / DM) + EPS); float v[8];
+#pragma unroll
+        for (int n = 0; n < 2; ++n)
+#pragma unroll
+            for (int j = 0; j < 4; j += 2) { const f32x2 g2 = (f32x2){acc[ai][0][m][n][j], acc[ai][0][m][n][j + 1]}, u2 = (f32x2){acc[ai][1][m][n][j], acc[ai][1][m][n][j + 1]};
+                const f32x2 o2 = ((g2 * rs) * sigm2(g2, rs * -1.4426950408889634f)) * (u2 * rs); v[4 * n + j] = o2.x; v[4 * n + j + 1] = o2.y; }
+        st16<true>(H + ((size_t)row * DFF + u.pn * 128 + wc * 32 + 8 * fq) * 2, pack8(v)); }
+}
+__device__ __forceinline__ void epi_ple(const Acc& acc, const Unit& u, int wr, int wc, int fr, int fq, float* U) {
+#pragma unroll
+    EPI_ROWS { const int row = EPI_ROW;
+#pragma unroll
+        for (int bj = 0; bj < 2; ++bj) { float* d = U + (size_t)row * DM + u.pn * 256 + EPI_COLT(bj); st16f<true>(d, acc[ai][bj][m][0]); st16f<true>(d + 4, acc[ai][bj][m][1]); } }
+}
+__device__ __forceinline__ void epi_pg(const Acc& acc, const Unit& u, int wr, int wc, int fr, int fq, const float* rss2, const float* x2, float* uo, float* rss3) {
+#pragma unroll
+    EPI_ROWS { const int row = EPI_ROW; const float rs = rsqrtf(rss2[row] * (1.0f / DM) + EPS); float part = 0.f;
+#pragma unroll
+        for (int bj = 0; bj < 2; ++bj) { const size_t e = (size_t)row * DM + u.pn * 256 + EPI_COLT(bj);
+#pragma unroll
+            for (int n = 0; n < 2; ++n) { const f32x4 xx = *(const f32x4*)(x2 + e + 4 * n), uu = *(const f32x4*)(uo + e + 4 * n); f32x4 y;
+#pragma unroll
+                for (int j = 0; j < 4; ++j) { y[j] = xx[j] + sigm(acc[ai][bj][m][n][j] * rs) * uu[j]; part += y[j] * y[j]; }
+                *(f32x4*)(uo + e + 4 * n) = y; } }
+        part += __shfl_xor(part, 16); part += __shfl_xor(part, 32);
+        if (fq == 0) atomicAdd(rss3 + row, part); }
+}
+__device__ __forceinline__ bool epi_dispatch(Acc& acc, const Unit& u, int wr, int wc, int fr, int fq, const Params& p) {
+    asm volatile("" : "+v"(fr), "+v"(fq));
+    asm volatile("" : "+s"(wr), "+s"(wc));
+    unsigned char* ws = p.ws; unsigned char* outb = (unsigned char*)p.out; float* rss = (float*)(ws + M_RSS);
+    switch (u.type) {
+    case T_IN: epi_in(acc, u, wr, wc, fr, fq, p); return false;
+    case T_BR: epi_br(acc, u, wr, wc, fr, fq, p); return false;
+    case T_OUT: epi_res<false>(acc, u, wr, wc, fr, fq, p.x_prompt, p.x_sample, (float*)(ws + WS_S4), ws + WS_S3, rss + MT); return false;
+    case T_GU: epi_gu(acc, u, wr, wc, fr, fq, rss + MT, ws + WS_S0); return false;
+    case T_PLE: epi_ple(acc, u, wr, wc, fr, fq, p.out); return false;
+    case T_DOWN: epi_res<true>(acc, u, wr, wc, fr, fq, (const float*)(ws + WS_S4), (const float*)(ws + WS_S4) + (size_t)MP * DM, (float*)(ws + WS_S4), ws + WS_S3, rss + 2 * MT); return false;
+    default: epi_pg(acc, u, wr, wc, fr, fq, rss + 2 * MT, (const float*)(ws + WS_S4), p.out, rss + 3 * MT); return false;
+    }
+}
+
+__device__ __forceinline__ void poll_ge(unsigned* w, unsigned need) {
+    unsigned spins = 0;
+    while ((unsigned)__builtin_amdgcn_readfirstlane(__hip_atomic_load(w, __ATOMIC_RELAXED, __HIP_MEMORY_SCOPE_AGENT)) < need) { __builtin_amdgcn_s_sleep(2); if (++spins > (1u << 21)) break; }
+}
+__device__ __forceinline__ void unit_ready(const Unit& u, unsigned* cnt) {
+    const int ty = u.type;
+    if (ty == T_IN || ty == T_GU || (ty == T_BR && u.part != 0)) return;
+    if (threadIdx.x < 64) {
+        if (ty == T_BR) poll_ge(cnt_at(cnt, 0, u.pm), 64u);
+        else if (ty == T_OUT) poll_ge(cnt_at(cnt, 1, u.pm), 32u);
+        else if (ty == T_PLE) poll_ge(cnt_at(cnt, 5, 0), gridDim.x);
+        else if (ty == T_DOWN) poll_ge(cnt_at(cnt, 2, u.pm), 176u);
+        else { poll_ge(cnt_at(cnt, 3, u.pm), 32u); poll_ge(cnt_at(cnt, 4, u.pm), 32u); }
+        __builtin_amdgcn_fence(__ATOMIC_ACQUIRE, "agent");
+        asm volatile("s_waitcnt vmcnt(0)" ::: "memory");
+    }
+    asm volatile("" ::: "memory"); __builtin_amdgcn_s_barrier(); asm volatile("" ::: "memory");
+}
+__device__ __forceinline__ void unit_done(const Unit& u, unsigned* cnt, LAS unsigned* larr) {
+    const int ty = u.type; int k;
+    if (ty == T_IN) { if (u.pn < 28) return; k = 0; } else if (ty == T_BR) { if (u.part == 0) { asm volatile("s_waitcnt vmcnt(0)" ::: "memory"); return; } k = 1; }
+    else if (ty == T_GU) k = 2; else if (ty == T_DOWN) k = 3; else if (ty == T_PLE) k = 4; else return;
+    asm volatile("s_waitcnt vmcnt(0)" ::: "memory");
+    if ((threadIdx.x & 63) == 0) __hip_atomic_fetch_add(cnt_at(cnt, k, u.pm), 1u, __ATOMIC_RELAXED, __HIP_MEMORY_SCOPE_AGENT);
+}
+
+__device__ __forceinline__ void gemm_stream(LAS unsigned char* lds, Stream& S, const Params& p) {
+    const int tid = opaque_tid(), wid = __builtin_amdgcn_readfirstlane(tid >> 6), lane = tid & 63, wr = wid >> 2, wc = wid & 3, fr = lane & 15, fq = lane >> 4;
+    int R0, C0; stage_rc(tid * 16, R0, C0); const unsigned rA2 = (unsigned)R0 * 2u, rB2 = (unsigned)((R0 & ~31) + perm32(R0 & 31)) * 2u, c2 = (unsigned)C0 * 2u;
     const size_t kstep = (size_t)(BK * 2);
-    const size_t hstep = (size_t)HALF * K * 2;
     const unsigned ldsw = (unsigned)wid * 1024u;
     const int aoff = lds_byte(wr * 64 + fr, fq * 8), boff = lds_byte(wc * 32 + fr, fq * 8);
 #define PG8_SA(b, h) (((b) * 2 + (h)) * HTB)
 #define PG8_SB(b, h) ((4 + (b) * 2 + (h)) * HTB)
-#define PG8_STAGE(bufoff, gbase, voff) do { _Pragma("unroll") for (int _i = 0; _i < 2; ++_i) \
-        __builtin_amdgcn_global_load_lds((const unsigned*)((const char*)(gbase) + (voff)[_i]), (LAS unsigned*)(lds + (bufoff) + ldsw + _i * 8192), 16, 0, 0); } while (0)
+#define PG8_STAGE(bufoff, gbase, r2, Kk) do { const unsigned _vo = (r2) * (unsigned)(Kk) + c2; _Pragma("unroll") for (int _i = 0; _i < 2; ++_i) \
+        __builtin_amdgcn_global_load_lds((const unsigned*)((const char*)(gbase) + (size_t)_i * ((size_t)128 * (Kk)) + _vo), (LAS unsigned*)(lds + (bufoff) + ldsw + _i * 8192), 16, 0, 0); } while (0)
 #define PG8_LDA(dst, b, h) do { _Pragma("unroll") for (int m = 0; m < 4; ++m) _Pragma("unroll") for (int k = 0; k < 2; ++k) dst[m][k] = *(const LAS bf16x8*)(lds + PG8_SA(b, h) + aoff + m * 2048 + k * 1024); } while (0)
 #define PG8_LDB(dst, b, h) do { _Pragma("unroll") for (int n = 0; n < 2; ++n) _Pragma("unroll") for (int k = 0; k < 2; ++k) dst[n][k] = *(const LAS bf16x8*)(lds + PG8_SB(b, h) + boff + n * 2048 + k * 1024); } while (0)
 #define PG8_MMA(ai, bj, At, Bt) do { __builtin_amdgcn_s_setprio(1); _Pragma("unroll") for (int m = 0; m < 4; ++m) _Pragma("unroll") for (int n = 0; n < 2; ++n) _Pragma("unroll") for (int k = 0; k < 2; ++k) \
@@ -104,8 +288,9 @@
 #define PG8_WAIT_L(n) asm volatile("s_waitcnt lgkmcnt(" #n ")" ::: "memory")
 #define PG8_BAR __builtin_amdgcn_s_barrier()
 #define PG8_SCHED __builtin_amdgcn_sched_barrier(0)
-    Unit cur, nxt; int ui = 0;
-    if (!S.next(0, cur)) return;
+    Unit cur, nxt;
+    bool have = S.next(cur);
+    unsigned* cnt = (unsigned*)(p.ws + M_CNT);
     Acc acc;
 #pragma unroll
     for (int a = 0; a < 2; ++a)
@@ -116,40 +301,47 @@
 #pragma unroll
                 for (int n = 0; n < 2; ++n) acc[a][b][m][n] = (f32x4){0.f, 0.f, 0.f, 0.f};
     bf16x8 At[4][2], B0[2][2], B1[2][2];
-    const char* cA = cur.A; const char* cB = cur.B;
-    PG8_STAGE(PG8_SB(0, 0), cB, voffB); PG8_STAGE(PG8_SA(0, 0), cA, voffA); PG8_STAGE(PG8_SB(0, 1), cB + hstep, voffB); PG8_STAGE(PG8_SA(0, 1), cA + hstep, voffA);
-    if (wr == 1) PG8_BAR;
-    PG8_WAIT_V(4); PG8_BAR;
-    PG8_STAGE(PG8_SB(1, 0), cB + kstep, voffB); PG8_STAGE(PG8_SA(1, 0), cA + kstep, voffA); PG8_STAGE(PG8_SB(1, 1), cB + hstep + kstep, voffB);
-    PG8_WAIT_V(6); PG8_BAR;
-    for (;;) {
-        const bool has_next = S.next(ui + 1, nxt);
-        const char* nA = has_next ? nxt.A : cA; const char* nB = has_next ? nxt.B : cB;
-        for (int t = 0; t < nt; t += 2) {
-            const bool last = (t == nt - 2);
-            const char* a1 = cA + (size_t)(t + 1) * kstep;
-            const char* a2 = last ? nA : cA + (size_t)(t + 2) * kstep; const char* b2 = last ? nB : cB + (size_t)(t + 2) * kstep;
-            const char* a3 = a2 + kstep; const char* b3 = b2 + kstep;
-            PG8_LDB(B0, 0, 0); PG8_SCHED; PG8_LDA(At, 0, 0); PG8_STAGE(PG8_SA(1, 1), a1 + hstep, voffA);
-            PG8_WAIT_L(8); PG8_BAR; PG8_WAIT_L(0); PG8_MMA(0, 0, At, B0); PG8_BAR; PG8_SCHED;
-            PG8_LDB(B1, 0, 1); PG8_STAGE(PG8_SB(0, 0), b2, voffB);
-            PG8_BAR; PG8_WAIT_L(0); PG8_MMA(0, 1, At, B1); PG8_BAR;
-            PG8_LDA(At, 0, 1); PG8_STAGE(PG8_SA(0, 0), a2, voffA);
-            PG8_BAR; PG8_WAIT_L(0); PG8_MMA(1, 0, At, B0); PG8_BAR; PG8_SCHED;
-            PG8_STAGE(PG8_SB(0, 1), b2 + hstep, voffB);
-            PG8_WAIT_V(6); PG8_BAR; PG8_MMA(1, 1, At, B1); PG8_BAR;
-            PG8_LDB(B0, 1, 0); PG8_SCHED; PG8_LDA(At, 1, 0); PG8_STAGE(PG8_SA(0, 1), a2 + hstep, voffA);
-            PG8_WAIT_L(8); PG8_BAR; PG8_WAIT_L(0); PG8_MMA(0, 0, At, B0); PG8_BAR; PG8_SCHED;
-            PG8_LDB(B1, 1, 1); PG8_STAGE(PG8_SB(1, 0), b3, voffB);
-            PG8_BAR; PG8_WAIT_L(0); PG8_MMA(0, 1, At, B1); PG8_BAR;
-            PG8_LDA(At, 1, 1); PG8_STAGE(PG8_SA(1, 0), a3, voffA);
-            PG8_BAR; PG8_WAIT_L(0); PG8_MMA(1, 0, At, B0); PG8_BAR; PG8_SCHED;
-            PG8_STAGE(PG8_SB(1, 1), b3 + hstep, voffB);
-            PG8_WAIT_V(6); PG8_BAR; PG8_MMA(1, 1, At, B1); PG8_BAR;
-        }
-        const bool keep = E(acc, cur, wr, wc, fr, fq);
-        if (!has_next) break;
-        if (!keep) {
+    while (have) {
+        const char* cA = cur.A; const char* cB = cur.B;
+        int cK = unit_K(cur.type); unsigned hsc = (unsigned)HALF * cK * 2;
+        if (SEG_MERGE) unit_ready(cur, cnt);
+        PG8_STAGE(PG8_SB(0, 0), cB, rB2, cK); PG8_STAGE(PG8_SA(0, 0), cA, rA2, cK); PG8_STAGE(PG8_SB(0, 1), cB + hsc, rB2, cK); PG8_STAGE(PG8_SA(0, 1), cA + hsc, rA2, cK);
+        if (wr == 1) PG8_BAR;
+        PG8_WAIT_V(4); PG8_BAR;
+        PG8_STAGE(PG8_SB(1, 0), cB + kstep, rB2, cK); PG8_STAGE(PG8_SA(1, 0), cA + kstep, rA2, cK); PG8_STAGE(PG8_SB(1, 1), cB + hsc + kstep, rB2, cK);
+        PG8_WAIT_V(6); PG8_BAR;
+        for (;;) {
+            const bool has_next = S.next(nxt);
+            const bool chain = has_next && !(nxt.type == T_OUT || nxt.type == T_PG);
+            const char* nA = chain ? nxt.A : cA; const char* nB = chain ? nxt.B : cB; const int nK = chain ? unit_K(nxt.type) : cK;
+            const unsigned hsn = (unsigned)HALF * nK * 2;
+            const int nt = cK / BK;
+            for (int t = 0; t < nt; t += 2) {
+                const bool last = (t == nt - 2);
+                const char* a1 = cA + (size_t)(t + 1) * kstep;
+                const char* a2 = last ? nA : cA + (size_t)(t + 2) * kstep; const char* b2 = last ? nB : cB + (size_t)(t + 2) * kstep;
+                const char* a3 = a2 + kstep; const char* b3 = b2 + kstep;
+                const int K2 = last ? nK : cK; const unsigned hs2 = last ? hsn : hsc;
+                if (SEG_MERGE && last && chain) unit_ready(nxt, cnt);
+                PG8_LDB(B0, 0, 0); PG8_SCHED; PG8_LDA(At, 0, 0); PG8_STAGE(PG8_SA(1, 1), a1 + hsc, rA2, cK);
+                PG8_WAIT_L(8); PG8_BAR; PG8_WAIT_L(0); PG8_MMA(0, 0, At, B0); PG8_BAR; PG8_SCHED;
+                PG8_LDB(B1, 0, 1); PG8_STAGE(PG8_SB(0, 0), b2, rB2, K2);
+                PG8_BAR; PG8_WAIT_L(0); PG8_MMA(0, 1, At, B1); PG8_BAR;
+                PG8_LDA(At, 0, 1); PG8_STAGE(PG8_SA(0, 0), a2, rA2, K2);
+                PG8_BAR; PG8_WAIT_L(0); PG8_MMA(1, 0, At, B0); PG8_BAR; PG8_SCHED;
+                PG8_STAGE(PG8_SB(0, 1), b2 + hs2, rB2, K2);
+                PG8_WAIT_V(6); PG8_BAR; PG8_MMA(1, 1, At, B1); PG8_BAR;
+                PG8_LDB(B0, 1, 0); PG8_SCHED; PG8_LDA(At, 1, 0); PG8_STAGE(PG8_SA(0, 1), a2 + hs2, rA2, K2);
+                PG8_WAIT_L(8); PG8_BAR; PG8_WAIT_L(0); PG8_MMA(0, 0, At, B0); PG8_BAR; PG8_SCHED;
+                PG8_LDB(B1, 1, 1); PG8_STAGE(PG8_SB(1, 0), b3, rB2, K2);
+                PG8_BAR; PG8_WAIT_L(0); PG8_MMA(0, 1, At, B1); PG8_BAR;
+                PG8_LDA(At, 1, 1); PG8_STAGE(PG8_SA(1, 0), a3, rA2, K2);
+                PG8_BAR; PG8_WAIT_L(0); PG8_MMA(1, 0, At, B0); PG8_BAR; PG8_SCHED;
+                PG8_STAGE(PG8_SB(1, 1), b3 + hs2, rB2, K2);
+                PG8_WAIT_V(6); PG8_BAR; PG8_MMA(1, 1, At, B1); PG8_BAR;
+            }
+            (void)epi_dispatch(acc, cur, wr, wc, fr, fq, p);
+            if (SEG_MERGE) unit_done(cur, cnt, (LAS unsigned*)(lds + LDS_BYTES - 8));
 #pragma unroll
             for (int a = 0; a < 2; ++a)
 #pragma unroll
@@ -158,12 +350,16 @@
                     for (int m = 0; m < 4; ++m)
 #pragma unroll
                         for (int n = 0; n < 2; ++n) acc[a][b][m][n] = (f32x4){0.f, 0.f, 0.f, 0.f};
-        }
-        cur = nxt; cA = nA; cB = nB; ++ui;
-    }
-    PG8_WAIT_V(0);
-    if (wr == 0) PG8_BAR;
-    PG8_BAR;
+            have = has_next;
+            if (!has_next) break;
+            cur = nxt;
+            if (!chain) break;
+            cA = nA; cB = nB; cK = nK; hsc = hsn;
+        }
+        PG8_WAIT_V(0);
+        if (wr == 0) PG8_BAR;
+        PG8_BAR;
+    }
 #undef PG8_SA
 #undef PG8_SB
 #undef PG8_STAGE
@@ -176,132 +372,19 @@
 #undef PG8_SCHED
 }
 
-#define EPI_ROWS for (int ai = 0; ai < 2; ++ai) _Pragma("unroll") for (int m = 0; m < 4; ++m)
-#define EPI_ROW (u.pm * 256 + ai * 128 + wr * 64 + m * 16 + fr)
-#define EPI_COLT(bj) ((bj) * 128 + wc * 32 + 8 * fq)
-
-struct Epi1 {
-    const float* rss0; const float* lbv; unsigned char* ws; unsigned char* outb;
-    template <int ACT> __device__ __forceinline__ void body(const Acc& acc, const Unit& u, int wr, int wc, int fr, int fq, unsigned char* base, int scol, float scale) const {
-#pragma unroll
-        EPI_ROWS { const int row = EPI_ROW; const float rs = rsqrtf(rss0[row] * (1.0f / DM) + EPS);
-#pragma unroll
-            for (int bj = 0; bj < 2; ++bj) { const int col = scol + EPI_COLT(bj); float v[8];
-#pragma unroll
-                for (int j = 0; j < 4; ++j) { v[j] = acc[ai][bj][m][0][j] * rs; v[4 + j] = acc[ai][bj][m][1][j] * rs; }
-                if (ACT == 0) {
-#pragma unroll
-                    for (int j = 0; j < 8; ++j) v[j] = v[j] * sigm(v[j]) * scale;
-                } else if (ACT == 1) {
-                    const f32x4 l0 = *(const f32x4*)(lbv + col), l1 = *(const f32x4*)(lbv + col + 4);
-                    const float lb[8] = {l0[0], l0[1], l0[2], l0[3], l1[0], l1[1], l1[2], l1[3]};
-                    h16x8 hv;
-#pragma unroll
-                    for (int j = 0; j < 8; ++j) hv[j] = (_Float16)__logf(lb[j] + (1.0f - lb[j]) * sigm(v[j]));
-                    *(h16x8*)(base + ((size_t)row * DM + col) * 2) = hv; continue;
-                } else if (ACT == 3) {
-#pragma unroll
-                    for (int j = 0; j < 8; ++j) v[j] = sigm(v[j]);
-                }
-                *(u32x4*)(base + ((size_t)row * DM + col) * 2) = pack8(v); } }
-    }
-    __device__ __forceinline__ bool operator()(Acc& acc, const Unit& u, int wr, int wc, int fr, int fq) const {
-        const int sec = u.pn >> 2, scol = (u.pn & 3) * 256;
-        unsigned char* base = sec == 0 ? outb : sec == 1 ? ws + WS_S1 : sec == 2 ? ws + WS_S2 : sec == 3 ? outb + A1 : sec == 4 ? ws + WS_S3 : sec == 5 ? ws + WS_S4 : sec == 6 ? ws + WS_S5 : sec == 7 ? ws + WS_S1 : ws + WS_S2;
-        if (sec == 0) body<0>(acc, u, wr, wc, fr, fq, base, scol, 0.08838834764831845f);
-        else if (sec == 1) body<1>(acc, u, wr, wc, fr, fq, base, scol, 1.f);
-        else if (sec == 3) body<0>(acc, u, wr, wc, fr, fq, base, scol, 1.f);
-        else if (sec >= 7) body<3>(acc, u, wr, wc, fr, fq, base, scol, 1.f);
-        else body<2>(acc, u, wr, wc, fr, fq, base, scol, 1.f);
-        return false;
-    }
-};
-
-struct EpiBr {
-    const unsigned char* SA; const unsigned char* SB; unsigned char* MIX;
-    __device__ __forceinline__ bool operator()(Acc& acc, const Unit& u, int wr, int wc, int fr, int fq) const {
-#pragma unroll
-        EPI_ROWS { const int row = EPI_ROW;
-#pragma unroll
-            for (int bj = 0; bj < 2; ++bj) { const size_t e = ((size_t)row * DM + u.pn * 256 + EPI_COLT(bj)) * 2;
-                float sb[8]; unpack8(*(const u32x4*)(SB + e), sb);
-                if (u.part == 0) { float sa[8]; unpack8(*(const u32x4*)(SA + e), sa);
-#pragma unroll
-                    for (int j = 0; j < 4; ++j) { acc[ai][bj][m][0][j] *= sa[j] * __builtin_amdgcn_rcpf(sb[j]); acc[ai][bj][m][1][j] *= sa[4 + j] * __builtin_amdgcn_rcpf(sb[4 + j]); }
-                } else { float v[8];
-#pragma unroll
-                    for (int j = 0; j < 4; ++j) { v[j] = acc[ai][bj][m][0][j] * sb[j]; v[4 + j] = acc[ai][bj][m][1][j] * sb[4 + j]; }
-                    *(u32x4*)(MIX + e) = pack8(v); } } }
-        return u.part == 0;
-    }
-};
-
-struct EpiRes {
-    const float* xi_p; const float* xi_s; float* xo; unsigned char* xob; float* rss;
-    __device__ __forceinline__ bool operator()(Acc& acc, const Unit& u, int wr, int wc, int fr, int fq) const {
-#pragma unroll
-        EPI_ROWS { const int row = EPI_ROW; float part = 0.f;
-            const float* xr = row < MP ? xi_p + (size_t)row * DM : xi_s + (size_t)(row - MP) * DM;
-#pragma unroll
-            for (int bj = 0; bj < 2; ++bj) { const int col = u.pn * 256 + EPI_COLT(bj);
-                const f32x4 x0 = *(const f32x4*)(xr + col), x1 = *(const f32x4*)(xr + col + 4);
-                const f32x4 y0 = x0 + acc[ai][bj][m][0], y1 = x1 + acc[ai][bj][m][1];
-                *(f32x4*)(xo + (size_t)row * DM + col) = y0; *(f32x4*)(xo + (size_t)row * DM + col + 4) = y1;
-                float v[8] = {y0[0], y0[1], y0[2], y0[3], y1[0], y1[1], y1[2], y1[3]};
-#pragma unroll
-                for (int j = 0; j < 8; ++j) part += v[j] * v[j];
-                *(u32x4*)(xob + ((size_t)row * DM + col) * 2) = pack8(v); }
-            part += __shfl_xor(part, 16); part += __shfl_xor(part, 32);
-            if (fq == 0) atomicAdd(rss + row, part); }
-        return false;
-    }
-};
-
-struct EpiGU {
-    const float* rss; unsigned char* H;
-    __device__ __forceinline__ bool operator()(Acc& acc, const Unit& u, int wr, int wc, int fr, int fq) const {
-#pragma unroll
-        EPI_ROWS { const int row = EPI_ROW; const float rs = rsqrtf(rss[row] * (1.0f / DM) + EPS); float v[8];
-#pragma unroll
-            for (int j = 0; j < 4; ++j) { const float g0 = acc[ai][0][m][0][j] * rs, g1 = acc[ai][0][m][1][j] * rs;
-                v[j] = g0 * sigm(g0) * (acc[ai][1][m][0][j] * rs); v[4 + j] = g1 * sigm(g1) * (acc[ai][1][m][1][j] * rs); }
-            *(u32x4*)(H + ((size_t)row * DFF + u.pn * 128 + wc * 32 + 8 * fq) * 2) = pack8(v); }
-        return false;
-    }
-};
-
-struct EpiF32 {
-    float* C;
-    __device__ __forceinline__ bool operator()(Acc& acc, const Unit& u, int wr, int wc, int fr, int fq) const {
-#pragma unroll
-        EPI_ROWS { const int row = EPI_ROW;
-#pragma unroll
-            for (int bj = 0; bj < 2; ++bj) { float* d = C + (size_t)row * DM + u.pn * 256 + EPI_COLT(bj); *(f32x4*)d = acc[ai][bj][m][0]; *(f32x4*)(d + 4) = acc[ai][bj][m][1]; } }
-        return false;
-    }
-};
-
-struct EpiPG {
-    const float* rss2; const float* x2; float* uo; float* rss3;
-    __device__ __forceinline__ bool operator()(Acc& acc, const Unit& u, int wr, int wc, int fr, int fq) const {
-#pragma unroll
-        EPI_ROWS { const int row = EPI_ROW; const float rs = rsqrtf(rss2[row] * (1.0f / DM) + EPS); float part = 0.f;
-#pragma unroll
-            for (int bj = 0; bj < 2; ++bj) { const size_t e = (size_t)row * DM + u.pn * 256 + EPI_COLT(bj);
-#pragma unroll
-                for (int n = 0; n < 2; ++n) { const f32x4 xx = *(const f32x4*)(x2 + e + 4 * n), uu = *(const f32x4*)(uo + e + 4 * n); f32x4 y;
-#pragma unroll
-                    for (int j = 0; j < 4; ++j) { y[j] = xx[j] + sigm(acc[ai][bj][m][n][j] * rs) * uu[j]; part += y[j] * y[j]; }
-                    *(f32x4*)(uo + e + 4 * n) = y; } }
-            part += __shfl_xor(part, 16); part += __shfl_xor(part, 32);
-            if (fq == 0) atomicAdd(rss3 + row, part); }
-        return false;
-    }
-};
-
 __device__ __forceinline__ void transpose_item(const float* W, int K, int N, int k0, int srccol0, const float* gain, bf16_t* WT, int dstrow0, LAS float* scr, int lane) {
-#pragma unroll 8
-    for (int i = 0; i < 32; ++i) { const int kk = 2 * i + (lane >> 5); float w = W[(size_t)(k0 + kk) * N + srccol0 + (lane & 31)]; if (gain) w *= gain[k0 + kk]; scr[kk * 33 + (lane & 31)] = w; }
+    float w[32], g[32];
+    const float* src = W + (size_t)(k0 + (lane >> 5)) * N + srccol0 + (lane & 31);
+#pragma unroll
+    for (int i = 0; i < 32; ++i) w[i] = src[(size_t)(2 * i) * N];
+    if (gain) {
+#pragma unroll
+        for (int i = 0; i < 32; ++i) g[i] = gain[k0 + 2 * i + (lane >> 5)];
+#pragma unroll
+        for (int i = 0; i < 32; ++i) w[i] *= g[i];
+    }
+#pragma unroll
+    for (int i = 0; i < 32; ++i) scr[(2 * i + (lane >> 5)) * 33 + (lane & 31)] = w[i];
     asm volatile("s_waitcnt lgkmcnt(0)" ::: "memory");
     const int c = lane & 7;
 #pragma unroll
@@ -310,24 +393,32 @@
         *(u32x4*)(WT + (size_t)(dstrow0 + n) * K + k0 + 8 * c) = o; }
     asm volatile("s_waitcnt lgkmcnt(0)" ::: "memory");
 }
-
 __device__ __forceinline__ void phase_prep(const Params& p, LAS unsigned char* lds) {
-    const int tid = threadIdx.x, wave = tid >> 6, lane = tid & 63;
+    const int tid = opaque_tid(), wave = tid >> 6, lane = tid & 63;
     const int gw = blockIdx.x * 8 + wave, NGW = gridDim.x * 8;
     unsigned char* ws = p.ws;
     float* rss = (float*)(ws + M_RSS);
-    for (int row = gw; row < MT; row += NGW) {
-        const float* xr = row < MP ? p.x_prompt + (size_t)row * DM : p.x_sample + (size_t)(row - MP) * DM;
-        f32x4 v[4]; float s = 0.f;
-#pragma unroll
-        for (int j = 0; j < 4; ++j) { v[j] = *(const f32x4*)(xr + 4 * lane + 256 * j); s += (v[j][0] * v[j][0] + v[j][1] * v[j][1]) + (v[j][2] * v[j][2] + v[j][3] * v[j][3]); }
-        s = wave_sum(s);
-        bf16_t* xb = (bf16_t*)(ws + WS_S0) + (size_t)row * DM;
-#pragma unroll
-        for (int j = 0; j < 4; ++j) { u32x2 o; o.x = pk2(v[j][0], v[j][1]); o.y = pk2(v[j][2], v[j][3]); *(u32x2*)(xb + 4 * lane + 256 * j) = o; }
-        if (lane == 0) { rss[row] = s; rss[MT + row] = 0.f; rss[2 * MT + row] = 0.f; rss[3 * MT + row] = 0.f; }
-    }
-    if (blockIdx.x == 0) { float* lbv = (float*)(ws + M_LB); for (int c = tid; c < 1024; c += 512) lbv[c] = 1.0f / (1.0f + __expf(p.lower_bounds[1024 + c] - p.lower_bounds[c])); }
+    for (int row0 = gw; row0 < MT; row0 += 2 * NGW) {
+        const int row1 = row0 + NGW; const bool has1 = row1 < MT; const int r1 = has1 ? row1 : row0;
+        const float* xr0 = row0 < MP ? p.x_prompt + (size_t)row0 * DM : p.x_sample + (size_t)(row0 - MP) * DM;
+        const float* xr1 = r1 < MP ? p.x_prompt + (size_t)r1 * DM : p.x_sample + (size_t)(r1 - MP) * DM;
+        f32x4 v[8]; float s0 = 0.f, s1 = 0.f;
+#pragma unroll
+        for (int j = 0; j < 4; ++j) { v[j] = *(const f32x4*)(xr0 + 4 * lane + 256 * j); v[4 + j] = *(const f32x4*)(xr1 + 4 * lane + 256 * j); }
+#pragma unroll
+        for (int j = 0; j < 4; ++j) { s0 += (v[j][0] * v[j][0] + v[j][1] * v[j][1]) + (v[j][2] * v[j][2] + v[j][3] * v[j][3]); s1 += (v[4 + j][0] * v[4 + j][0] + v[4 + j][1] * v[4 + j][1]) + (v[4 + j][2] * v[4 + j][2] + v[4 + j][3] * v[4 + j][3]); }
+        s0 = wave_sum(s0); s1 = wave_sum(s1);
+        bf16_t* xb0 = (bf16_t*)(ws + WS_S0) + (size_t)row0 * DM; bf16_t* xb1 = (bf16_t*)(ws + WS_S0) + (size_t)r1 * DM;
+#pragma unroll
+        for (int j = 0; j < 4; ++j) { u32x2 o; o.x = pk2(v[j][0], v[j][1]); o.y = pk2(v[j][2], v[j][3]); *(u32x2*)(xb0 + 4 * lane + 256 * j) = o; }
+        if (has1) {
+#pragma unroll
+            for (int j = 0; j < 4; ++j) { u32x2 o; o.x = pk2(v[4 + j][0], v[4 + j][1]); o.y = pk2(v[4 + j][2], v[4 + j][3]); *(u32x2*)(xb1 + 4 * lane + 256 * j) = o; }
+        }
+        if (lane == 0) { rss[row0] = s0; rss[MT + row0] = 0.f; rss[2 * MT + row0] = 0.f; rss[3 * MT + row0] = 0.f;
+            if (has1) { rss[row1] = s1; rss[MT + row1] = 0.f; rss[2 * MT + row1] = 0.f; rss[3 * MT + row1] = 0.f; } }
+    }
+    if (blockIdx.x == 0) { float* lbv = (float*)(ws + M_LB); for (int c = tid; c < 1024; c += 512) lbv[c] = 1.0f / (1.0f + fexp(p.lower_bounds[1024 + c] - p.lower_bounds[c])); }
     LAS float* scr = (LAS float*)(lds + wave * 8448);
     constexpr int I_IN = 16 * (NIN / 32), I_SQ = 16 * 32, I_GU = 16 * (2 * DFF / 32), I_D = (DFF / 64) * 32, I_PLE = (PLE / 64) * 32;
     constexpr int NIT = I_IN + 4 * I_SQ + I_GU + I_D + I_PLE;
@@ -345,20 +436,24 @@
     }
 }
 
-__device__ __forceinline__ void phase_pconv(const Params& p) {
+__device__ __forceinline__ void phase_pconv(const Params& p, unsigned* cnt) {
     const size_t n4 = (size_t)MT * PLE / 4;
-    u32x2* dst = (u32x2*)(p.ws + WS_TAIL);
-    for (size_t i = (size_t)blockIdx.x * 512 + threadIdx.x; i < n4; i += (size_t)gridDim.x * 512) {
+    unsigned long long* dst = (unsigned long long*)(p.ws + WS_TAIL);
+    for (size_t i = (size_t)blockIdx.x * 512 + opaque_tid(); i < n4; i += (size_t)gridDim.x * 512) {
         const size_t e = i * 4; const float* src = e < (size_t)MP * PLE ? p.p_prompt + e : p.p_sample + (e - (size_t)MP * PLE);
-        const f32x4 v = *(const f32x4*)src; u32x2 o; o.x = pk2(v[0], v[1]); o.y = pk2(v[2], v[3]); dst[i] = o;
-    }
+        const f32x4 v = *(const f32x4*)src;
+        dst[i] = (unsigned long long)pk2(v[0], v[1]) | ((unsigned long long)pk2(v[2], v[3]) << 32);
+    }
+    asm volatile("s_waitcnt vmcnt(0)" ::: "memory");
+    __syncthreads();
+    if (threadIdx.x == 0) { __builtin_amdgcn_fence(__ATOMIC_RELEASE, "agent"); asm volatile("s_waitcnt vmcnt(0)" ::: "memory"); __hip_atomic_fetch_add(cnt_at(cnt, 5, 0), 1u, __ATOMIC_RELAXED, __HIP_MEMORY_SCOPE_AGENT); }
 }
 
 __device__ __forceinline__ void phase_conv(const Params& p) {
     unsigned char* ws = p.ws;
     unsigned char* Bg = ws + WS_S3; const unsigned char* Cg = ws + WS_S4; const unsigned char* Hc = ws + WS_S5;
     const int ntask = (MT / 8) * 128;
-    for (int task = blockIdx.x * 512 + threadIdx.x; task < ntask; task += gridDim.x * 512) {
+    for (int task = blockIdx.x * 512 + opaque_tid(); task < ntask; task += gridDim.x * 512) {
         const int run = task >> 7, c0 = (task & 127) * 8, t0 = run * 8;
         const bool prm = t0 < MP; const int tl = prm ? (t0 & 4095) : ((t0 - MP) & 63), T = prm ? 4096 : 64, sq = prm ? (t0 >> 12) : ((t0 - MP) >> 6);
         float w0[8], w1[8], w2[8], u1[8], u2[8];
@@ -414,7 +509,7 @@
 }
 
 __device__ __forceinline__ void hg_load(const Params& p, LAS unsigned char* lds, int row0, int h) {
-    const int tid = threadIdx.x;
+    const int tid = opaque_tid();
     const unsigned char* LOGF = p.ws + WS_S1; const unsigned char* V = p.ws + WS_S2;
     LAS float* BC = (LAS float*)(lds + L_BC); LAS bf16_t* VV = (LAS bf16_t*)(lds + L_VV);
 #pragma unroll
@@ -426,18 +521,27 @@
 }
 
 __device__ __forceinline__ void phase_U(const Params& p, LAS unsigned char* lds) {
-    const int tid = threadIdx.x, wave = tid >> 6, lane = tid & 63, fr = lane & 15, fq = lane >> 4;
+    const int tid = opaque_tid(), wave = tid >> 6, lane = tid & 63, fr = lane & 15, fq = lane >> 4;
     LAS float* BC = (LAS float*)(lds + L_BC); LAS bf16_t* KT = (LAS bf16_t*)(lds + L_KH); LAS bf16_t* VV = (LAS bf16_t*)(lds + L_VV);
     LAS float* segtot = (LAS float*)(lds + L_SM); LAS float* dkv = segtot + 640;
     bf16_t* UT = (bf16_t*)(p.ws + WS_S4); float* DK = (float*)(p.ws + M_DK);
+    h16x8 plf[2]; u32x4 pvv[2];
+#define HG_ISSUE(it_) do { const int _ci = (it_) >> 3, _h = (it_) & 7; _Pragma("unroll") for (int i = 0; i < 2; ++i) { const int v = tid + 512 * i, t = v >> 4, c8 = (v & 15) * 8; \
+        const size_t e = ((size_t)(_ci * 64 + t) * DM + _h * 128 + c8) * 2; plf[i] = *(const h16x8*)(p.ws + WS_S1 + e); pvv[i] = *(const u32x4*)(p.ws + WS_S2 + e); } } while (0)
+#define HG_COMMIT() do { _Pragma("unroll") for (int i = 0; i < 2; ++i) { const int v = tid + 512 * i, t = v >> 4, c8 = (v & 15) * 8; \
+        *(LAS f32x4*)(BC + t * 128 + c8) = (f32x4){(float)plf[i][0], (float)plf[i][1], (float)plf[i][2], (float)plf[i][3]}; \
+        *(LAS f32x4*)(BC + t * 128 + c8 + 4) = (f32x4){(float)plf[i][4], (float)plf[i][5], (float)plf[i][6], (float)plf[i][7]}; \
+        *(LAS u32x4*)(VV + t * 136 + c8) = pvv[i]; } } while (0)
+    if ((int)blockIdx.x < NITEM) HG_ISSUE((int)blockIdx.x);
     for (int it = blockIdx.x; it < NITEM; it += gridDim.x) {
         const int ci = it >> 3, h = it & 7, row0 = ci * 64;
-        hg_load(p, lds, row0, h);
+        HG_COMMIT();
+        if (it + (int)gridDim.x < NITEM) HG_ISSUE(it + (int)gridDim.x);
         __syncthreads();
         const int ch = tid & 127, seg = tid >> 7;
         float kk[16], bl[16]; float run = 0.f;
 #pragma unroll
-        for (int j = 0; j < 16; ++j) { const float lf = BC[(seg * 16 + j) * 128 + ch]; kk[j] = 1.0f - __expf(lf); run += lf; bl[j] = run; }
+        for (int j = 0; j < 16; ++j) { const float lf = BC[(seg * 16 + j) * 128 + ch]; kk[j] = 1.0f - fexp(lf); run += lf; bl[j] = run; }
         segtot[seg * 128 + ch] = run;
         __syncthreads();
         const float s0 = segtot[ch], s1 = segtot[128 + ch], s2 = segtot[256 + ch], s3 = segtot[384 + ch];
@@ -445,11 +549,11 @@
         const float off = seg == 0 ? 0.f : seg == 1 ? s0 : seg == 2 ? s0 + s1 : s0 + s1 + s2;
         float kv[16];
 #pragma unroll
-        for (int j = 0; j < 16; ++j) kv[j] = kk[j] * __expf(blast - (off + bl[j]));
+        for (int j = 0; j < 16; ++j) kv[j] = kk[j] * fexp(blast - (off + bl[j]));
         u32x4 w0, w1; w0.x = pk2(kv[0], kv[1]); w0.y = pk2(kv[2], kv[3]); w0.z = pk2(kv[4], kv[5]); w0.w = pk2(kv[6], kv[7]);
         w1.x = pk2(kv[8], kv[9]); w1.y = pk2(kv[10], kv[11]); w1.z = pk2(kv[12], kv[13]); w1.w = pk2(kv[14], kv[15]);
         *(LAS u32x4*)(KT + ch * 72 + seg * 16) = w0; *(LAS u32x4*)(KT + ch * 72 + seg * 16 + 8) = w1;
-        if (seg == 0) { const float dk = __expf(blast); dkv[ch] = dk; if (ci < 256) DK[(size_t)it * 128 + ch] = dk; }
+        if (seg == 0) { const float dk = fexp(blast); dkv[ch] = dk; if (ci < 256) DK[(size_t)it * 128 + ch] = dk; }
         __syncthreads();
         const int kb = wave;
         bf16x8 a[2];
@@ -476,7 +580,7 @@
 
 __device__ __forceinline__ void phase_scan(const Params& p) {
     bf16_t* UT = (bf16_t*)(p.ws + WS_S4); const float* DK = (const float*)(p.ws + M_DK);
-    for (int gid = blockIdx.x * 512 + threadIdx.x; gid < 32 * 4096; gid += gridDim.x * 512) {
+    for (int gid = blockIdx.x * 512 + opaque_tid(); gid < 32 * 4096; gid += gridDim.x * 512) {
         const int e4 = gid & 4095, bh = gid >> 12, b = bh >> 3, h = bh & 7, v = e4 >> 5, k4 = (e4 & 31) * 4;
         f32x4 S = (f32x4){0.f, 0.f, 0.f, 0.f};
         for (int c0 = 0; c0 < 64; c0 += 8) {
@@ -495,7 +599,7 @@
 }
 
 __device__ __forceinline__ void phase_O(const Params& p, LAS unsigned char* lds) {
-    const int tid = threadIdx.x, wave = tid >> 6, lane = tid & 63, fr = lane & 15, fq = lane >> 4;
+    const int tid = opaque_tid(), wave = tid >> 6, lane = tid & 63, fr = lane & 15, fq = lane >> 4;
     LAS float* BC = (LAS float*)(lds + L_BC); LAS bf16_t* QH = (LAS bf16_t*)(lds + L_QH); LAS bf16_t* QT = (LAS bf16_t*)(lds + L_QT);
     LAS bf16_t* KH = (LAS bf16_t*)(lds + L_KH); LAS bf16_t* VV = (LAS bf16_t*)(lds + L_VV); LAS bf16_t* PP = (LAS bf16_t*)(lds + L_PP);
     LAS float* segtot = (LAS float*)(lds + L_SM); LAS float* rvec = segtot + 512; LAS float* OO = (LAS float*)(lds + L_O);
@@ -503,12 +607,26 @@
     unsigned char* Q = (unsigned char*)p.out; const unsigned char* G = (const unsigned char*)p.out + A1;
     for (int it = blockIdx.x; it < NITEM; it += gridDim.x) {
         const int ci = it >> 3, h = it & 7, row0 = ci * 64;
-        hg_load(p, lds, row0, h);
+        h16x8 lfv[2]; u32x4 vvv[2], qv[2], gv[2]; bf16x8 sf[4][4];
+        { const unsigned char* LOGF = p.ws + WS_S1; const unsigned char* V = p.ws + WS_S2;
+#pragma unroll
+            for (int i = 0; i < 2; ++i) { const int v = tid + 512 * i, t = v >> 4, c8 = (v & 15) * 8; const size_t e = ((size_t)(row0 + t) * DM + h * 128 + c8) * 2;
+                lfv[i] = *(const h16x8*)(LOGF + e); vvv[i] = *(const u32x4*)(V + e); qv[i] = *(const u32x4*)(Q + e); }
+#pragma unroll
+            for (int vi = 0; vi < 4; ++vi)
+#pragma unroll
+                for (int k = 0; k < 4; ++k) sf[vi][k] = *(const bf16x8*)(ST + (size_t)it * 16384 + (((wave & 1) * 4 + vi) * 16 + fr) * 128 + k * 32 + fq * 8);
+            { const int t = tid >> 3, part = tid & 7; const size_t e = ((size_t)(row0 + t) * DM + h * 128 + part * 16) * 2; gv[0] = *(const u32x4*)(G + e); gv[1] = *(const u32x4*)(G + e + 16); }
+#pragma unroll
+            for (int i = 0; i < 2; ++i) { const int v = tid + 512 * i, t = v >> 4, c8 = (v & 15) * 8;
+                *(LAS f32x4*)(BC + t * 128 + c8) = (f32x4){(float)lfv[i][0], (float)lfv[i][1], (float)lfv[i][2], (float)lfv[i][3]};
+                *(LAS f32x4*)(BC + t * 128 + c8 + 4) = (f32x4){(float)lfv[i][4], (float)lfv[i][5], (float)lfv[i][6], (float)lfv[i][7]};
+                *(LAS u32x4*)(VV + t * 136 + c8) = vvv[i]; } }
         __syncthreads();
         { const int ch = tid & 127, seg = tid >> 7;
             float kk[16], bl[16]; float run = 0.f;
 #pragma unroll
-            for (int j = 0; j < 16; ++j) { const float lf = BC[(seg * 16 + j) * 128 + ch]; kk[j] = 1.0f - __expf(lf); run += lf; bl[j] = run; }
+            for (int j = 0; j < 16; ++j) { const float lf = BC[(seg * 16 + j) * 128 + ch]; kk[j] = 1.0f - fexp(lf); run += lf; bl[j] = run; }
             segtot[seg * 128 + ch] = run;
             __syncthreads();
             const float s0 = segtot[ch], s1 = segtot[128 + ch], s2 = segtot[256 + ch];
@@ -516,15 +634,15 @@
             const float off = seg == 0 ? 0.f : seg == 1 ? s0 : seg == 2 ? s0 + s1 : s0 + s1 + s2;
 #pragma unroll
             for (int j = 0; j < 16; ++j) { const float bc = off + bl[j]; const int t = seg * 16 + j; BC[t * 128 + ch] = bc;
-                const float kv = kk[j] * __expf(fminf(r - bc, 80.f)); KH[t * 136 + ch] = (bf16_t)(pk2(kv, 0.f) & 0xffffu); }
+                const float kv = kk[j] * fexp(fminf(r - bc, 80.f)); KH[t * 136 + ch] = (bf16_t)(pk2(kv, 0.f) & 0xffffu); }
             if (seg == 0) rvec[ch] = r;
         }
         __syncthreads();
 #pragma unroll
         for (int i = 0; i < 2; ++i) { const int v = tid + 512 * i, t = v >> 4, c8 = (v & 15) * 8; float q[8], qh[8], qt[8];
-            unpack8(*(const u32x4*)(Q + ((size_t)(row0 + t) * DM + h * 128 + c8) * 2), q);
-#pragma unroll
-            for (int j = 0; j < 8; ++j) { const float bc = BC[t * 128 + c8 + j]; qh[j] = q[j] * __expf(fmaxf(bc - rvec[c8 + j], -80.f)); qt[j] = q[j] * __expf(bc); }
+            unpack8(qv[i], q);
+#pragma unroll
+            for (int j = 0; j < 8; ++j) { const float bc = BC[t * 128 + c8 + j]; qh[j] = q[j] * fexp(fmaxf(bc - rvec[c8 + j], -80.f)); qt[j] = q[j] * fexp(bc); }
             *(LAS u32x4*)(QH + t * 136 + c8) = pack8(qh); *(LAS u32x4*)(QT + t * 136 + c8) = pack8(qt); }
         __syncthreads();
         const int tb = wave >> 1;
@@ -546,13 +664,10 @@
             for (int k = 0; k < 4; ++k) qa[k] = *(const LAS bf16x8*)(QT + (tb * 16 + fr) * 136 + k * 32 + fq * 8);
 #pragma unroll
             for (int vi = 0; vi < 4; ++vi) { const int vb = (wave & 1) * 4 + vi; f32x4 acc = (f32x4){0.f, 0.f, 0.f, 0.f};
-                bf16x8 sf[4];
-#pragma unroll
-                for (int k = 0; k < 4; ++k) sf[k] = *(const bf16x8*)(ST + (size_t)it * 16384 + (vb * 16 + fr) * 128 + k * 32 + fq * 8);
 #pragma unroll
                 for (int ss = 0; ss < 2; ++ss) { const bf16x8 vf = tr_frag(VV, 136, ss * 32, vb * 16, lane); acc = __builtin_amdgcn_mfma_f32_16x16x32_bf16(vf, pa[ss], acc, 0, 0, 0); }
 #pragma unroll
-                for (int k = 0; k < 4; ++k) acc = __builtin_amdgcn_mfma_f32_16x16x32_bf16(sf[k], qa[k], acc, 0, 0, 0);
+                for (int k = 0; k < 4; ++k) acc = __builtin_amdgcn_mfma_f32_16x16x32_bf16(sf[vi][k], qa[k], acc, 0, 0, 0);
                 *(LAS f32x4*)(OO + (tb * 16 + fr) * 132 + vb * 16 + fq * 4) = acc; }
         }
         __syncthreads();
@@ -563,7 +678,7 @@
             const float rstd = rsqrtf(ss * (1.0f / 128.f) + EPS);
             const size_t e = ((size_t)(row0 + t) * DM + h * 128 + part * 16) * 2;
 #pragma unroll
-            for (int hh = 0; hh < 2; ++hh) { float g[8], y[8]; unpack8(*(const u32x4*)(G + e + hh * 16), g);
+            for (int hh = 0; hh < 2; ++hh) { float g[8], y[8]; unpack8(gv[hh], g);
 #pragma unroll
                 for (int j = 0; j < 8; ++j) y[j] = o[hh * 8 + j] * rstd * p.hg_norm[part * 16 + hh * 8 + j] * g[j];
                 *(u32x4*)(Q + e + hh * 16) = pack8(y); }
@@ -573,7 +688,7 @@
 }
 
 __device__ __forceinline__ void phase_final(const Params& p) {
-    const int wave = threadIdx.x >> 6, lane = threadIdx.x & 63; const float* rss3 = (const float*)(p.ws + M_RSS) + 3 * MT;
+    const int tid_ = opaque_tid(); const int wave = tid_ >> 6, lane = tid_ & 63; const float* rss3 = (const float*)(p.ws + M_RSS) + 3 * MT;
     for (int row = blockIdx.x * 8 + wave; row < MT; row += gridDim.x * 8) {
         const float rs = rsqrtf(rss3[row] * (1.0f / DM) + EPS); float* y = p.out + (size_t)row * DM;
 #pragma unroll
@@ -598,7 +713,7 @@
 struct XcdBarrier { unsigned* bar; unsigned x; volatile LAS unsigned* st; };
 __device__ __forceinline__ XcdBarrier xcd_barrier_post(unsigned* bar, volatile LAS unsigned* st) {
     XcdBarrier b; b.bar = bar; b.x = xb_xcc_id(); b.st = st;
-    if (threadIdx.x == 0) (void)xb_add(&bar[XB_XCNT(b.x)], 1u);
+    if (threadIdx.x == 0) st[3] = xb_add(&bar[XB_XCNT(b.x)], 1u);
     return b;
 }
 __device__ __forceinline__ void xcd_barrier_complete(unsigned* bar, unsigned x, unsigned& nloc, unsigned& nx) {
@@ -648,22 +763,24 @@
     LAS unsigned char* lds = (LAS unsigned char*)smem;
     cg::grid_group grid = cg::this_grid();
     unsigned char* ws = p.ws; unsigned char* outb = (unsigned char*)p.out;
-    float* rss = (float*)(ws + M_RSS);
     const int G = gridDim.x, c = blockIdx.x;
-    const size_t ts1024 = (size_t)256 * 1024 * 2;
+    unsigned* cnt = (unsigned*)(ws + M_CNT);
 
     volatile LAS unsigned* xbw = (volatile LAS unsigned*)(lds + LDS_BYTES - 16);
     if (threadIdx.x == 0) { xbw[0] = 0u; xbw[1] = 0u; xbw[2] = 0u; xbw[3] = 0u; }
     __syncthreads();
     const XcdBarrier xb = xcd_barrier_post((unsigned*)(ws + M_BAR), xbw);
     if (p.ws == nullptr) grid.sync();
+#define RUN_STREAM(mode_, lo_, hi_) do { Stream S{ws, outb, mode_, G, (lo_) + c, hi_, 0, 0}; gemm_stream(lds, S, p); } while (0)
     phase_prep(p, lds);
     xcd_barrier(xb);
-    {
-        SchedTiles S{(const char*)(ws + WS_S0), (const char*)(ws + WS_TAIL), ts1024, MT / 256, 28, 0, G, c};
-        Epi1 E{rss, (const float*)(ws + M_LB), ws, outb};
-        gemm_phase(lds, 1024, S, E);
-    }
+    int c8 = c, cx = c;
+    { unsigned* bar = (unsigned*)(ws + M_BAR); bool ok = (G == 256);
+#pragma unroll
+        for (int j = 0; j < 16; ++j) { const unsigned n = xb_ld(&bar[XB_XCNT(j)]); ok = ok && (n == (j < 8 ? 32u : 0u)); }
+        const unsigned rank = xbw[3], xcc = xb.x;
+        if (ok && rank < 32u && xcc < 8u) { c8 = (int)(rank * 8u + xcc); cx = (int)(xcc * 32u + rank); } }
+    { Stream S{ws, outb, 0, G, c8, 1904, 0, 0}; gemm_stream(lds, S, p); }
     xcd_barrier(xb);
     phase_conv(p);
     xcd_barrier(xb);
@@ -673,47 +790,11 @@
     xcd_barrier(xb);
     phase_O(p, lds);
     xcd_barrier(xb);
-    {
-        SchedTiles S{(const char*)(ws + WS_S0), (const char*)(ws + WS_TAIL), ts1024, MT / 256, 8, 28, G, c};
-        Epi1 E{rss, (const float*)(ws + M_LB), ws, outb};
-        gemm_phase(lds, 1024, S, E);
-    }
+    { Stream S{ws, outb, 1, G, cx, 560, 0, 0}; gemm_stream(lds, S, p); }
+    { Stream S{ws, outb, 1, G, 544 + ((cx + 128) & 255), 1088, 0, 0}; gemm_stream(lds, S, p); }
     xcd_barrier(xb);
-    phase_pconv(p);
-    {
-        SchedBranch S{(const char*)outb, (const char*)(ws + M_BTA), (const char*)(ws + WS_S3), (const char*)(ws + M_BTB), ts1024, MT / 256, 4, G, c};
-        EpiBr E{ws + WS_S1, ws + WS_S2, ws + WS_S5};
-        gemm_phase(lds, 1024, S, E);
-    }
-    xcd_barrier(xb);
-    {
-        SchedTiles S{(const char*)(ws + WS_S5), (const char*)(ws + M_BTO), ts1024, MT / 256, 4, 0, G, c};
-        EpiRes E{p.x_prompt, p.x_sample, (float*)(ws + WS_S0), ws + WS_S2, rss + MT};
-        gemm_phase(lds, 1024, S, E);
-    }
-    xcd_barrier(xb);
-    {
-        SchedTiles S{(const char*)(ws + WS_S2), (const char*)(ws + M_BTGU), ts1024, MT / 256, 22, 0, G, c};
-        EpiGU E{rss + MT, ws + WS_S3};
-        gemm_phase(lds, 1024, S, E);
-    }
-    xcd_barrier(xb);
-    {
-        SchedTiles S{(const char*)(ws + WS_S3), (const char*)(ws + M_BTD), (size_t)256 * DFF * 2, MT / 256, 4, 0, G, c};
-        EpiRes E{(const float*)(ws + WS_S0), (const float*)(ws + WS_S0) + (size_t)MP * DM, (float*)(ws + WS_S0), ws + WS_S2, rss + 2 * MT};
-        gemm_phase(lds, DFF, S, E);
-    }
-    {
-        SchedTiles S{(const char*)(ws + WS_TAIL), (const char*)(ws + M_BTPLE), (size_t)256 * PLE * 2, MT / 256, 4, 0, G, c};
-        EpiF32 E{p.out};
-        gemm_phase(lds, PLE, S, E);
-    }
-    xcd_barrier(xb);
-    {
-        SchedTiles S{(const char*)(ws + WS_S2), (const char*)(ws + M_BTPG), ts1024, MT / 256, 4, 0, G, c};
-        EpiPG E{rss + 2 * MT, (const float*)(ws + WS_S0), p.out, rss + 3 * MT};
-        gemm_phase(lds, 1024, S, E);
-    }
+    phase_pconv(p, cnt);
+    { Stream S{ws, outb, 2, G, cx, 2312, 0, 0}; gemm_stream(lds, S, p); }
     xcd_barrier(xb);
     phase_final(p);
 }
@@ -731,7 +812,7 @@
         grid_blocks = cus * per_cu;
     }
     if (grid_blocks < 0) return;
-    if (hipMemsetAsync((unsigned char*)d_ws + M_BAR, 0, 16384, stream) != hipSuccess) { fprintf(stderr, "kernel_launch: memset failed\n"); return; }
+    if (hipMemsetAsync((unsigned char*)d_ws + M_BAR, 0, CTL_BYTES, stream) != hipSuccess) { fprintf(stderr, "kernel_launch: memset failed\n"); return; }
     Params p{};
     const float** f = (const float**)&p;
     for (int i = 0; i < 21; ++i) f[i] = (const float*)d_in[i];
```
